# Kernel optimization log

Measured on AMD Instinct MI355X. Metric: run time of the kernel, lower is better.

The kernel has to match this reference:

```python
"""Hybrid diffusion / flow-matching backbone: DEPTH layers over latent tokens with a context prefix.

Each layer: adaLN-modulated pre-RMSNorm -> three parallel token mixers fed by one combined input
projection (multi-head latent attention, bidirectional chunked gated linear attention,
bidirectional chunkwise retention) -> per-branch projections to D_MODEL merged by per-channel
sigmoid gates -> output projection -> adaLN-gated residual; then adaLN-modulated pre-RMSNorm ->
gated MLP with a width-3 depthwise convolution -> adaLN-gated residual.
Context tokens pass through the same weights, are modulated by c_ctx and read only context;
latent tokens read all context tokens and all latent tokens (no causal masking).

Inputs: x (BATCH, SEQ, D_MODEL), c (BATCH, D_MODEL), ctx (BATCH, CTX_LEN, D_MODEL),
c_ctx (D_MODEL,), per-layer weights stacked on a leading DEPTH axis.
Output: latent stream (BATCH, SEQ, D_MODEL).
"""
import jax
import jax.numpy as jnp
from jax import lax

D_MODEL = 1024
BATCH = 4
SEQ = 8192
DEPTH = 2

CTX_LEN = 256
GRID_W = 64
N_BRANCH = 3
BRANCH_W = 512
MLA_HEADS = 8
MLA_NOPE = 64
MLA_ROPE = 32
MLA_QK = MLA_NOPE + MLA_ROPE
MLA_V = BRANCH_W // MLA_HEADS
MLA_Q_LORA = 256
MLA_KV_LORA = 128
GLA_HEADS = 4
GLA_DK = (D_MODEL // 2) // GLA_HEADS
GLA_DV = BRANCH_W // GLA_HEADS
GLA_GATE_RANK = 16
GLA_GATE_NORMALIZER = 16.0
RET_HEADS = 4
RET_DK = BRANCH_W // RET_HEADS
RET_DV = BRANCH_W // RET_HEADS
D_FF = 2816
CONV_W = 3
CHUNK = 64
Q_BLOCK = 128
ROPE_THETA = 10000.0
RET_THETA = 10000.0
EPS = 1e-6
F32 = jnp.float32

IN_LAYOUT = (
    ('mla_q', MLA_Q_LORA),
    ('mla_kv', MLA_KV_LORA),
    ('mla_kr', MLA_ROPE),
    ('gla_q', GLA_HEADS * GLA_DK),
    ('gla_k', GLA_HEADS * GLA_DK),
    ('gla_v', GLA_HEADS * GLA_DV),
    ('gla_g', GLA_HEADS * GLA_DV),
    ('gla_rf', GLA_GATE_RANK),
    ('gla_rb', GLA_GATE_RANK),
    ('ret_q', RET_HEADS * RET_DK),
    ('ret_k', RET_HEADS * RET_DK),
    ('ret_v', RET_HEADS * RET_DV),
    ('ret_g', RET_HEADS * RET_DV),
    ('gate_mla', D_MODEL),
    ('gate_gla', D_MODEL),
    ('gate_ret', D_MODEL),
)
N_IN = sum(width for _, width in IN_LAYOUT)
CTX_SIDE = ('mla_kv', 'mla_kr', 'gla_k', 'gla_v', 'gla_rf', 'gla_rb', 'ret_k', 'ret_v')
QUERY_SIDE = ('mla_q', 'gla_q', 'gla_g', 'ret_q', 'ret_g', 'gate_mla', 'gate_gla', 'gate_ret')


def rms_norm(x, w=None):
    x32 = x.astype(F32)
    y = x32 * lax.rsqrt(jnp.mean(x32 * x32, axis=-1, keepdims=True) + EPS)
    if w is not None:
        y = y * w.astype(F32)
    return y.astype(x.dtype)


def modulate(x, shift, scale):
    return x * (1 + scale) + shift


def split_heads(t, n_heads):
    b, s, _ = t.shape
    return t.reshape(b, s, n_heads, -1).transpose(0, 2, 1, 3)


def merge_heads(t):
    b, h, s, d = t.shape
    return t.transpose(0, 2, 1, 3).reshape(b, s, h * d)


def in_proj(a, w, names):
    out, start = {}, 0
    for name, width in IN_LAYOUT:
        if name in names:
            out[name] = a @ w[:, start:start + width]
        start += width
    return out


def rope_tables(pos, dim, theta):
    inv = theta ** (-jnp.arange(dim // 2, dtype=F32) * 2.0 / dim)
    ang = pos.astype(F32)[:, None] * inv[None, :]
    return jnp.cos(ang), jnp.sin(ang)


def retention_tables(pos):
    inv = 1.0 / (RET_THETA ** jnp.linspace(0.0, 1.0, RET_DK // 2, dtype=F32))
    ang = pos.astype(F32)[:, None] * inv[None, :]
    return jnp.cos(ang), jnp.sin(ang)


def rotate_half(x, cos, sin):
    n = x.shape[-1] // 2
    x1, x2 = x[..., :n], x[..., n:]
    return jnp.concatenate([x1 * cos - x2 * sin, x1 * sin + x2 * cos], axis=-1).astype(x.dtype)


def axial_rope(x, tabs):
    cos_r, sin_r, cos_c, sin_c = tabs
    half = x.shape[-1] // 2
    return jnp.concatenate([rotate_half(x[..., :half], cos_r, sin_r),
                            rotate_half(x[..., half:], cos_c, sin_c)], axis=-1)


def mla_rope(t, tabs):
    if tabs is None:
        return t
    return jnp.concatenate([t[..., :MLA_NOPE], axial_rope(t[..., MLA_NOPE:], tabs)], axis=-1)


def mla_queries(cq, q_norm_a, w_qb, q_norm, tabs):
    q = split_heads(rms_norm(cq, q_norm_a) @ w_qb, MLA_HEADS)
    return mla_rope(rms_norm(q, q_norm), tabs)


def mla_keys_values(ckv, kr, kv_norm_a, w_kvb, k_norm, tabs):
    kv = split_heads(rms_norm(ckv, kv_norm_a) @ w_kvb, MLA_HEADS)
    b, h, t, _ = kv.shape
    k_rope = jnp.broadcast_to(kr[:, None], (b, h, t, MLA_ROPE))
    k = rms_norm(jnp.concatenate([kv[..., :MLA_NOPE], k_rope], axis=-1), k_norm)
    return mla_rope(k, tabs), kv[..., MLA_NOPE:]


def attend(q, k, v):
    s = jnp.einsum('bhqd,bhkd->bhqk', q, k, preferred_element_type=F32) * (MLA_QK ** -0.5)
    p = jax.nn.softmax(s, axis=-1).astype(v.dtype)
    return jnp.einsum('bhqk,bhkd->bhqd', p, v)


def blocked_attend(q, k, v):
    b, h, s, d = q.shape
    qb = jnp.moveaxis(q.reshape(b, h, s // Q_BLOCK, Q_BLOCK, d), 2, 0)
    ob = lax.map(lambda qi: attend(qi, k, v), qb)
    return jnp.moveaxis(ob, 0, 2).reshape(b, h, s, v.shape[-1])


def chunk_mask(inclusive):
    idx = jnp.arange(CHUNK)
    return idx[:, None] >= idx[None, :] if inclusive else idx[:, None] > idx[None, :]


def gla_chunk_scan(q, k, v, log_a, s0, inclusive):
    b_, h, t, dk = k.shape
    dv = v.shape[-1]
    n = t // CHUNK
    kc = k.reshape(b_, h, n, CHUNK, dk).astype(F32)
    vc = v.reshape(b_, h, n, CHUNK, dv).astype(F32)
    cum = jnp.cumsum(log_a.reshape(b_, h, n, CHUNK, dk).astype(F32), axis=3)
    cum_last = cum[:, :, :, -1]
    inc = jnp.einsum('bhnjd,bhnjv->bhndv', kc * jnp.exp(cum_last[:, :, :, None] - cum), vc)

    def step(s, xs):
        decay, u = xs
        return decay[..., None] * s + u, s

    s_final, s_start = lax.scan(step, s0, (jnp.moveaxis(jnp.exp(cum_last), 2, 0), jnp.moveaxis(inc, 2, 0)))
    if q is None:
        return None, s_final
    s_start = jnp.moveaxis(s_start, 0, 2)
    q_dec = q.reshape(b_, h, n, CHUNK, dk).astype(F32) * jnp.exp(cum)
    att = jnp.einsum('bhnid,bhnjd->bhnij', q_dec, kc * jnp.exp(-cum))
    att = jnp.where(chunk_mask(inclusive), att, 0.0)
    o = jnp.einsum('bhnij,bhnjv->bhniv', att, vc) + jnp.einsum('bhnid,bhndv->bhniv', q_dec, s_start)
    return o.reshape(b_, h, t, dv).astype(v.dtype), s_final


def ret_chunk_scan(q, k, v, log_g, s0, inclusive):
    b_, h, t, dk = k.shape
    dv = v.shape[-1]
    n = t // CHUNK
    idx = jnp.arange(CHUNK, dtype=F32)
    lg = log_g.astype(F32)
    kc = k.reshape(b_, h, n, CHUNK, dk).astype(F32)
    vc = v.reshape(b_, h, n, CHUNK, dv).astype(F32)
    zeta = jnp.exp((CHUNK - 1 - idx)[None, :] * lg[:, None])
    inc = jnp.einsum('bhnjd,bhnjv->bhndv', kc * zeta[None, :, None, :, None], vc)
    g_chunk = jnp.exp(CHUNK * lg)[None, :, None, None]

    def step(s, u):
        return g_chunk * s + u, s

    s_final, s_start = lax.scan(step, s0, jnp.moveaxis(inc, 2, 0))
    if q is None:
        return None, s_final
    s_start = jnp.moveaxis(s_start, 0, 2)
    mask = chunk_mask(inclusive)
    rel = jnp.where(mask, idx[:, None] - idx[None, :], 0.0)
    dmat = jnp.where(mask[None], jnp.exp(rel[None] * lg[:, None, None]), 0.0)
    xi = jnp.exp((idx + 1.0)[None, :] * lg[:, None])
    qc = q.reshape(b_, h, n, CHUNK, dk).astype(F32)
    att = jnp.einsum('bhnid,bhnjd->bhnij', qc, kc) * dmat[None, :, None]
    o = (jnp.einsum('bhnij,bhnjv->bhniv', att, vc)
         + jnp.einsum('bhnid,bhndv->bhniv', qc, s_start) * xi[None, :, None, :, None])
    return o.reshape(b_, h, t, dv).astype(v.dtype), s_final


def scan_both_directions(chunk_fn, q, k, v, dec_f, dec_b, s_f, s_b, per_token_decay):
    rev = lambda t: None if t is None else jnp.flip(t, axis=2)
    o_f, s_f = chunk_fn(q, k, v, dec_f, s_f, True)
    o_b, s_b = chunk_fn(rev(q), rev(k), rev(v), rev(dec_b) if per_token_decay else dec_b, s_b, False)
    o = None if q is None else o_f + rev(o_b)
    return o, s_f, s_b


def gla_log_decay(r, w2, b):
    return jax.nn.log_sigmoid((r @ w2 + b).astype(F32)) / GLA_GATE_NORMALIZER


def gated_head_norm(o, g, w):
    return merge_heads(rms_norm(o, w)).astype(g.dtype) * jax.nn.silu(g)


def gated_merge(ys, gs, b_gate, w_branch, w_out):
    out = None
    for n in range(N_BRANCH):
        term = jax.nn.sigmoid(gs[n] + b_gate[n]) * (ys[n] @ w_branch[n])
        out = term if out is None else out + term
    return out @ w_out


def token_mixers(a, ac, need_ctx, lat_tabs, ret_lat_tabs, ret_ctx_tabs, w_in, b_gate,
                 mla_q_norm_a, mla_w_qb, mla_kv_norm_a, mla_w_kvb, mla_q_norm, mla_k_norm,
                 gla_w_gk2, gla_b_gk, gla_o_norm, ret_decay, w_branch, w_out):
    bsz = a.shape[0]
    p = in_proj(a, w_in, CTX_SIDE + QUERY_SIDE)
    pc = in_proj(ac, w_in, CTX_SIDE + QUERY_SIDE if need_ctx else CTX_SIDE)

    k_c, v_c = mla_keys_values(pc['mla_kv'], pc['mla_kr'], mla_kv_norm_a, mla_w_kvb, mla_k_norm, None)
    k_l, v_l = mla_keys_values(p['mla_kv'], p['mla_kr'], mla_kv_norm_a, mla_w_kvb, mla_k_norm, lat_tabs)
    q_l = mla_queries(p['mla_q'], mla_q_norm_a, mla_w_qb, mla_q_norm, lat_tabs)
    y_mla = merge_heads(blocked_attend(q_l, jnp.concatenate([k_c, k_l], axis=2),
                                       jnp.concatenate([v_c, v_l], axis=2)))

    def gla_inputs(z, with_q):
        q = split_heads(z['gla_q'], GLA_HEADS) * (GLA_DK ** -0.5) if with_q else None
        k = split_heads(z['gla_k'], GLA_HEADS)
        v = split_heads(z['gla_v'], GLA_HEADS)
        la_f = split_heads(gla_log_decay(z['gla_rf'], gla_w_gk2[0], gla_b_gk[0]), GLA_HEADS)
        la_b = split_heads(gla_log_decay(z['gla_rb'], gla_w_gk2[1], gla_b_gk[1]), GLA_HEADS)
        return q, k, v, la_f, la_b

    zg = jnp.zeros((bsz, GLA_HEADS, GLA_DK, GLA_DV), F32)
    o_gc, sg_f, sg_b = scan_both_directions(gla_chunk_scan, *gla_inputs(pc, need_ctx), zg, zg, True)
    o_gl, _, _ = scan_both_directions(gla_chunk_scan, *gla_inputs(p, True), sg_f, sg_b, True)
    y_gla = gated_head_norm(o_gl, p['gla_g'], gla_o_norm)

    log_g = -jnp.exp(ret_decay.astype(F32))

    def ret_inputs(z, tabs, with_q):
        q = rotate_half(split_heads(z['ret_q'], RET_HEADS), *tabs) if with_q else None
        k = rotate_half(split_heads(z['ret_k'], RET_HEADS), *tabs) * (RET_DK ** -0.5)
        v = split_heads(z['ret_v'], RET_HEADS)
        return q, k, v

    zr = jnp.zeros((bsz, RET_HEADS, RET_DK, RET_DV), F32)
    o_rc, sr_f, sr_b = scan_both_directions(ret_chunk_scan, *ret_inputs(pc, ret_ctx_tabs, need_ctx),
                                            log_g[0], log_g[1], zr, zr, False)
    o_rl, _, _ = scan_both_directions(ret_chunk_scan, *ret_inputs(p, ret_lat_tabs, True),
                                      log_g[0], log_g[1], sr_f, sr_b, False)
    y_ret = gated_head_norm(o_rl, p['ret_g'], None)

    y = gated_merge((y_mla, y_gla, y_ret), (p['gate_mla'], p['gate_gla'], p['gate_ret']),
                    b_gate, w_branch, w_out)
    if not need_ctx:
        return y, None
    q_c = mla_queries(pc['mla_q'], mla_q_norm_a, mla_w_qb, mla_q_norm, None)
    y_c = gated_merge((merge_heads(attend(q_c, k_c, v_c)),
                       gated_head_norm(o_gc, pc['gla_g'], gla_o_norm),
                       gated_head_norm(o_rc, pc['ret_g'], None)),
                      (pc['gate_mla'], pc['gate_gla'], pc['gate_ret']), b_gate, w_branch, w_out)
    return y, y_c


def conv_ffn(a, w_in, w_dw, b_dw, w_out):
    gate = a @ w_in[:, :D_FF]
    up = a @ w_in[:, D_FF:]
    gate = lax.conv_general_dilated(gate, w_dw[:, None, :], window_strides=(1,),
                                    padding=[(CONV_W // 2, CONV_W // 2)],
                                    dimension_numbers=('NWC', 'WIO', 'NWC'),
                                    feature_group_count=D_FF) + b_dw
    return (jax.nn.gelu(gate) * up) @ w_out


def setup_inputs(seed: int = 0) -> dict:
    key = jax.random.key(seed)
    ks = iter(jax.random.split(key, 32))

    def nrm(shape, scale):
        return scale * jax.random.normal(next(ks), shape, F32)

    def gain(shape):
        return 1.0 + nrm(shape, 0.02)

    L, D = DEPTH, D_MODEL
    ret_base = jnp.log(-jnp.log1p(-(2.0 ** (-5.0 - jnp.arange(RET_HEADS, dtype=F32)))))
    return {
        'x': nrm((BATCH, SEQ, D), 1.0),
        'c': nrm((BATCH, D), 1.0),
        'ctx': nrm((BATCH, CTX_LEN, D), 1.0),
        'c_ctx': nrm((D,), 1.0),
        'w_ada': nrm((L, D, 6 * D), 0.5 * D ** -0.5),
        'b_ada': nrm((L, 6 * D), 0.02),
        'norm1_w': gain((L, D)),
        'norm2_w': gain((L, D)),
        'w_in': nrm((L, D, N_IN), D ** -0.5),
        'b_gate': nrm((L, N_BRANCH, D), 0.02),
        'mla_q_norm_a': gain((L, MLA_Q_LORA)),
        'mla_w_qb': nrm((L, MLA_Q_LORA, MLA_HEADS * MLA_QK), MLA_Q_LORA ** -0.5),
        'mla_kv_norm_a': gain((L, MLA_KV_LORA)),
        'mla_w_kvb': nrm((L, MLA_KV_LORA, MLA_HEADS * (MLA_NOPE + MLA_V)), MLA_KV_LORA ** -0.5),
        'mla_q_norm': gain((L, MLA_QK)),
        'mla_k_norm': gain((L, MLA_QK)),
        'gla_w_gk2': nrm((L, 2, GLA_GATE_RANK, GLA_HEADS * GLA_DK), GLA_GATE_RANK ** -0.5),
        'gla_b_gk': nrm((L, 2, GLA_HEADS * GLA_DK), 0.1),
        'gla_o_norm': gain((L, GLA_DV)),
        'ret_decay': ret_base + nrm((L, 2, RET_HEADS), 0.01),
        'w_branch': nrm((L, N_BRANCH, BRANCH_W, D), BRANCH_W ** -0.5),
        'w_out': nrm((L, D, D), D ** -0.5),
        'w_ffn_in': nrm((L, D, 2 * D_FF), D ** -0.5),
        'w_dw': nrm((L, CONV_W, D_FF), CONV_W ** -0.5),
        'b_dw': nrm((L, D_FF), 0.02),
        'w_ffn_out': nrm((L, D_FF, D), D_FF ** -0.5),
    }


def reference(x, c, ctx, c_ctx, w_ada, b_ada, norm1_w, norm2_w, w_in, b_gate,
              mla_q_norm_a, mla_w_qb, mla_kv_norm_a, mla_w_kvb, mla_q_norm, mla_k_norm,
              gla_w_gk2, gla_b_gk, gla_o_norm, ret_decay, w_branch, w_out,
              w_ffn_in, w_dw, b_dw, w_ffn_out):
    seq = x.shape[1]
    ctx_len = ctx.shape[1]
    rows = seq // GRID_W
    row_pos = jnp.repeat(jnp.arange(rows), GRID_W)
    col_pos = jnp.tile(jnp.arange(GRID_W), rows)
    cos_r, sin_r = rope_tables(row_pos, MLA_ROPE // 2, ROPE_THETA)
    cos_c, sin_c = rope_tables(col_pos, MLA_ROPE // 2, ROPE_THETA)
    lat_tabs = (cos_r, sin_r, cos_c, sin_c)
    ret_ctx_tabs = retention_tables(jnp.arange(ctx_len))
    ret_lat_tabs = retention_tables(ctx_len + jnp.arange(seq))
    cond = jax.nn.silu(c)
    cond_c = jax.nn.silu(c_ctx)
    h, hc = x, ctx
    for l in range(DEPTH):
        need_ctx = l < DEPTH - 1
        mod = jnp.split((cond @ w_ada[l] + b_ada[l])[:, None, :], 6, axis=-1)
        mod_c = jnp.split(cond_c @ w_ada[l] + b_ada[l], 6, axis=-1)
        a = modulate(rms_norm(h, norm1_w[l]), mod[0], mod[1])
        ac = modulate(rms_norm(hc, norm1_w[l]), mod_c[0], mod_c[1])
        y, y_c = token_mixers(a, ac, need_ctx, lat_tabs, ret_lat_tabs, ret_ctx_tabs, w_in[l], b_gate[l],
                              mla_q_norm_a[l], mla_w_qb[l], mla_kv_norm_a[l], mla_w_kvb[l],
                              mla_q_norm[l], mla_k_norm[l], gla_w_gk2[l], gla_b_gk[l], gla_o_norm[l],
                              ret_decay[l], w_branch[l], w_out[l])
        h = h + mod[2] * y
        h = h + mod[5] * conv_ffn(modulate(rms_norm(h, norm2_w[l]), mod[3], mod[4]),
                                  w_ffn_in[l], w_dw[l], b_dw[l], w_ffn_out[l])
        if need_ctx:
            hc = hc + mod_c[2] * y_c
            hc = hc + mod_c[5] * conv_ffn(modulate(rms_norm(hc, norm2_w[l]), mod_c[3], mod_c[4]),
                                          w_ffn_in[l], w_dw[l], b_dw[l], w_ffn_out[l])
    return h
```

## Files before the change

### kernel.hip

```cpp
#include <hip/hip_runtime.h>
#include <hip/hip_bf16.h>
#include <hip/hip_cooperative_groups.h>
#include <cstdio>
#include <cstdint>
namespace cg = cooperative_groups;
#define DI __device__ __forceinline__
#define LAS __attribute__((address_space(3)))
namespace pg8 {
#define PG8_LAS __attribute__((address_space(3)))
typedef unsigned short bf16_t;
typedef short bf16x8 __attribute__((ext_vector_type(8)));
typedef float f32x4 __attribute__((ext_vector_type(4)));
typedef unsigned u32x4 __attribute__((ext_vector_type(4)));
constexpr int BM = 256, BK = 64, HALF = 128, HTB = HALF * BK * 2  , STAGE_BYTES = 8 * HTB, NXCD = 8, WGM = 8;

__host__ __device__ __forceinline__ int lds_byte(int r, int c) { const int st = (r >> 4) * 2 + (c >> 5), rr = r & 15, cc = c & 31, ob = rr * 64 + cc * 2; return st * 1024 + (ob ^ (((ob >> 9) & 1) << 5)); }
__host__ __device__ __forceinline__ void stage_rc(int b, int& R, int& C) { const int st = b / 1024, sb = b % 1024, swz = sb ^ (((sb >> 9) & 1) << 5); R = (st >> 1) * 16 + swz / 64; C = (st & 1) * 32 + (swz % 64) / 2; }
__host__ __device__ __forceinline__ int perm32(int rho) { const int n = rho >> 4, i = rho & 15; return 8 * (i >> 2) + 4 * n + (i & 3); }

struct Unit { int pm, pn; };
struct Gemm { const bf16_t* A; const bf16_t* Bt; int M, N, K, lda; };

struct StaticOrder {
    int nM, nN, nwg, G, c;
    __host__ __device__ void init(int M, int N, int G_, int c_) { nM = M / BM; nN = N / BM; nwg = nM * nN; G = G_; c = c_; }
    __host__ __device__ bool next(int i, Unit& u) const {
        const long L = (long)i * G + c; if (L >= nwg) return false;
        int wgid = (int)L; { const int q = nwg / NXCD, r = nwg % NXCD, xcd = wgid % NXCD, off = wgid / NXCD; wgid = (xcd < r ? xcd * (q + 1) : r * (q + 1) + (xcd - r) * q) + off; }
        const int nig = WGM * nN, gid = wgid / nig, fm = gid * WGM, gsz = (nM - fm) < WGM ? (nM - fm) : WGM;
        u.pm = fm + ((wgid % nig) % gsz); u.pn = (wgid % nig) / gsz; return true;
    }
    __device__ __forceinline__ void a_ready(const Unit&) const {}
    __device__ __forceinline__ void done(const Unit&) const {}
};

__device__ __forceinline__ unsigned cvt_pk_bf16(float lo, float hi) { unsigned r; asm volatile("v_cvt_pk_bf16_f32 %0, %1, %2" : "=v"(r) : "v"(lo), "v"(hi)); return r; }
template <class Epi, class Sched, bool ALIGN_EPI = false, bool SP2 = false>
__device__ __forceinline__ void gemm_phase(PG8_LAS unsigned char* lds, const Gemm g, const Sched& S, const Epi& E) {
    const int tid = threadIdx.x, wid = __builtin_amdgcn_readfirstlane(tid >> 6), lane = tid & 63, wr = wid >> 2, wc = wid & 3, fr = lane & 15, fq = lane >> 4;
    const int K = g.K, nt = K / BK;
    unsigned voffA[2], voffB[2];
#pragma unroll
    for (int i = 0; i < 2; ++i) { int R, C; stage_rc(tid * 16 + i * 8192, R, C); const int Rb = Epi::PERM ? ((R & ~31) + perm32(R & 31)) : R;
        voffA[i] = (unsigned)(R * g.lda + C) * 2u; voffB[i] = (unsigned)(Rb * K + C) * 2u; }
    const size_t kstep = (size_t)(BK * 2);
    const size_t hstep = (size_t)HALF * K * 2;
    const size_t tstep = 2 * hstep; const size_t hstepA = (size_t)HALF * g.lda * 2; const size_t tstepA = 2 * hstepA;
    const unsigned ldsw = (unsigned)wid * 1024u;
    const int aoff = lds_byte(wr * 64 + fr, fq * 8), boff = lds_byte(wc * 32 + fr, fq * 8);
#define PG8_SA(b, h) (((b) * 2 + (h)) * HTB)
#define PG8_SB(b, h) ((4 + (b) * 2 + (h)) * HTB)
#define PG8_STAGE(bufoff, gbase, voff) do { _Pragma("unroll") for (int _i = 0; _i < 2; ++_i) \
        __builtin_amdgcn_global_load_lds((const unsigned*)((const char*)(gbase) + (voff)[_i]), (PG8_LAS unsigned*)(lds + (bufoff) + ldsw + _i * 8192), 16, 0, 0); } while (0)
#define PG8_LDA(dst, b, h) do { _Pragma("unroll") for (int m = 0; m < 4; ++m) _Pragma("unroll") for (int k = 0; k < 2; ++k) dst[m][k] = *(const PG8_LAS bf16x8*)(lds + PG8_SA(b, h) + aoff + m * 2048 + k * 1024); } while (0)
#define PG8_LDB(dst, b, h) do { _Pragma("unroll") for (int n = 0; n < 2; ++n) _Pragma("unroll") for (int k = 0; k < 2; ++k) dst[n][k] = *(const PG8_LAS bf16x8*)(lds + PG8_SB(b, h) + boff + n * 2048 + k * 1024); } while (0)
#define PG8_MMA(ai, bj, At, Bt) do { __builtin_amdgcn_s_setprio(1); _Pragma("unroll") for (int m = 0; m < 4; ++m) _Pragma("unroll") for (int n = 0; n < 2; ++n) _Pragma("unroll") for (int k = 0; k < 2; ++k) \
        acc[ai][bj][m][n] = __builtin_amdgcn_mfma_f32_16x16x32_bf16(Bt[n][k], At[m][k], acc[ai][bj][m][n], 0, 0, 0); __builtin_amdgcn_s_setprio(0); } while (0)
#define PG8_WAIT_V(n) asm volatile("s_waitcnt vmcnt(" #n ")" ::: "memory")
#define PG8_WAIT_L(n) asm volatile("s_waitcnt lgkmcnt(" #n ")" ::: "memory")
#define PG8_BAR __builtin_amdgcn_s_barrier()
#define PG8_SCHED __builtin_amdgcn_sched_barrier(0)
    Unit cur, nxt; int ui = 0;
    if (!S.next(0, cur)) return;
    f32x4 acc[2][2][4][2];
#pragma unroll
    for (int a = 0; a < 2; ++a)
#pragma unroll
        for (int b = 0; b < 2; ++b)
#pragma unroll
            for (int m = 0; m < 4; ++m)
#pragma unroll
                for (int n = 0; n < 2; ++n) acc[a][b][m][n] = (f32x4){0.f, 0.f, 0.f, 0.f};
    bf16x8 At[4][2], B0[2][2], B1[2][2];
    const char* cA = (const char*)g.A + (size_t)cur.pm * tstepA; const char* cB = (const char*)g.Bt + (size_t)cur.pn * tstep;
    S.a_ready(cur);
    if constexpr (SP2) {
        PG8_STAGE(PG8_SB(0, 0), cB, voffB); PG8_STAGE(PG8_SB(0, 1), cB + hstep, voffB); PG8_STAGE(PG8_SA(0, 0), cA, voffA); PG8_STAGE(PG8_SA(0, 1), cA + hstepA, voffA);
        if (wr == 1) PG8_BAR;
        PG8_WAIT_V(2); PG8_BAR;
        PG8_STAGE(PG8_SB(1, 0), cB + kstep, voffB); PG8_STAGE(PG8_SA(1, 0), cA + kstep, voffA); PG8_STAGE(PG8_SB(1, 1), cB + hstep + kstep, voffB);
        PG8_WAIT_V(6); PG8_BAR;
    } else {
        PG8_STAGE(PG8_SB(0, 0), cB, voffB); PG8_STAGE(PG8_SA(0, 0), cA, voffA); PG8_STAGE(PG8_SB(0, 1), cB + hstep, voffB); PG8_STAGE(PG8_SA(0, 1), cA + hstepA, voffA);
        if (wr == 1) PG8_BAR;
        PG8_WAIT_V(4); PG8_BAR;
        PG8_STAGE(PG8_SB(1, 0), cB + kstep, voffB); PG8_STAGE(PG8_SA(1, 0), cA + kstep, voffA); PG8_STAGE(PG8_SB(1, 1), cB + hstep + kstep, voffB);
        PG8_WAIT_V(6); PG8_BAR;
    }
    for (;;) {
        const bool has_next = S.next(ui + 1, nxt);
        const char* nA = has_next ? (const char*)g.A + (size_t)nxt.pm * tstepA : cA; const char* nB = has_next ? (const char*)g.Bt + (size_t)nxt.pn * tstep : cB;
        for (int t = 0; t < nt; t += 2) {
            const bool last = (t == nt - 2);
            const char* a1 = cA + (size_t)(t + 1) * kstep;
            const char* a2 = last ? nA : cA + (size_t)(t + 2) * kstep; const char* b2 = last ? nB : cB + (size_t)(t + 2) * kstep;
            const char* a3 = a2 + kstep; const char* b3 = b2 + kstep;
            if (last && has_next) S.a_ready(nxt);
            if constexpr (SP2) {
            PG8_LDB(B0, 0, 0); PG8_LDB(B1, 0, 1); PG8_SCHED; PG8_LDA(At, 0, 0); PG8_STAGE(PG8_SA(1, 1), a1 + hstepA, voffA);
            PG8_WAIT_V(8); PG8_WAIT_L(0); PG8_BAR; PG8_MMA(0, 0, At, B0); PG8_MMA(0, 1, At, B1); PG8_BAR; PG8_SCHED;
            PG8_LDA(At, 0, 1); PG8_STAGE(PG8_SB(0, 0), b2, voffB); PG8_STAGE(PG8_SB(0, 1), b2 + hstep, voffB); PG8_STAGE(PG8_SA(0, 0), a2, voffA);
            PG8_WAIT_V(8); PG8_WAIT_L(0); PG8_BAR; PG8_MMA(1, 0, At, B0); PG8_MMA(1, 1, At, B1); PG8_BAR; PG8_SCHED;
            PG8_LDB(B0, 1, 0); PG8_LDB(B1, 1, 1); PG8_SCHED; PG8_LDA(At, 1, 0); PG8_STAGE(PG8_SA(0, 1), a2 + hstepA, voffA);
            PG8_WAIT_V(8); PG8_WAIT_L(0); PG8_BAR; PG8_MMA(0, 0, At, B0); PG8_MMA(0, 1, At, B1); PG8_BAR; PG8_SCHED;
            PG8_LDA(At, 1, 1); PG8_STAGE(PG8_SB(1, 0), b3, voffB); PG8_STAGE(PG8_SB(1, 1), b3 + hstep, voffB); PG8_STAGE(PG8_SA(1, 0), a3, voffA);
            PG8_WAIT_V(8); PG8_WAIT_L(0); PG8_BAR; PG8_MMA(1, 0, At, B0); PG8_MMA(1, 1, At, B1); PG8_BAR; PG8_SCHED;
            } else {
            PG8_LDB(B0, 0, 0); PG8_SCHED; PG8_LDA(At, 0, 0); PG8_STAGE(PG8_SA(1, 1), a1 + hstepA, voffA);
            PG8_WAIT_L(8); PG8_BAR; PG8_WAIT_L(0); PG8_MMA(0, 0, At, B0); PG8_BAR; PG8_SCHED;
            PG8_LDB(B1, 0, 1); PG8_STAGE(PG8_SB(0, 0), b2, voffB);
            PG8_BAR; PG8_WAIT_L(0); PG8_MMA(0, 1, At, B1); PG8_BAR;
            PG8_LDA(At, 0, 1); PG8_STAGE(PG8_SA(0, 0), a2, voffA);
            PG8_BAR; PG8_WAIT_L(0); PG8_MMA(1, 0, At, B0); PG8_BAR; PG8_SCHED;
            PG8_STAGE(PG8_SB(0, 1), b2 + hstep, voffB);
            PG8_WAIT_V(6); PG8_BAR; PG8_MMA(1, 1, At, B1); PG8_BAR;
            PG8_LDB(B0, 1, 0); PG8_SCHED; PG8_LDA(At, 1, 0); PG8_STAGE(PG8_SA(0, 1), a2 + hstepA, voffA);
            PG8_WAIT_L(8); PG8_BAR; PG8_WAIT_L(0); PG8_MMA(0, 0, At, B0); PG8_BAR; PG8_SCHED;
            PG8_LDB(B1, 1, 1); PG8_STAGE(PG8_SB(1, 0), b3, voffB);
            PG8_BAR; PG8_WAIT_L(0); PG8_MMA(0, 1, At, B1); PG8_BAR;
            PG8_LDA(At, 1, 1); PG8_STAGE(PG8_SA(1, 0), a3, voffA);
            PG8_BAR; PG8_WAIT_L(0); PG8_MMA(1, 0, At, B0); PG8_BAR; PG8_SCHED;
            PG8_STAGE(PG8_SB(1, 1), b3 + hstep, voffB);
            PG8_WAIT_V(6); PG8_BAR; PG8_MMA(1, 1, At, B1); PG8_BAR;
            }
        }
        if constexpr (ALIGN_EPI) { if (wr == 0) PG8_BAR; }
        if constexpr (!Epi::AFTER_DRAIN) { E(acc, cur, wr, wc, fr, fq); S.done(cur); }
        if (!has_next) break;
#pragma unroll
        for (int a = 0; a < 2; ++a)
#pragma unroll
            for (int b = 0; b < 2; ++b)
#pragma unroll
                for (int m = 0; m < 4; ++m)
#pragma unroll
                    for (int n = 0; n < 2; ++n) acc[a][b][m][n] = (f32x4){0.f, 0.f, 0.f, 0.f};
        cur = nxt; cA = nA; cB = nB; ++ui;
        if constexpr (ALIGN_EPI) { if (wr == 1) PG8_BAR; }
    }
    PG8_WAIT_V(0);
    if constexpr (!ALIGN_EPI) { if (wr == 0) PG8_BAR; }
    PG8_BAR;
    if constexpr (Epi::AFTER_DRAIN) { E.fused(acc, cur, wr, wc, fr, fq, lds, wid, lane); S.done(cur); }
#undef PG8_SA
#undef PG8_SB
#undef PG8_STAGE
#undef PG8_LDA
#undef PG8_LDB
#undef PG8_MMA
#undef PG8_WAIT_V
#undef PG8_WAIT_L
#undef PG8_BAR
#undef PG8_SCHED
}
}

typedef unsigned short bf16_t;
typedef short bf16x8 __attribute__((ext_vector_type(8)));
typedef short s16x4 __attribute__((ext_vector_type(4)));
typedef float f32x4 __attribute__((ext_vector_type(4)));
typedef float f32x2 __attribute__((ext_vector_type(2)));
typedef float f32x16 __attribute__((ext_vector_type(16)));
typedef unsigned u32x4 __attribute__((ext_vector_type(4)));
typedef unsigned u32x2 __attribute__((ext_vector_type(2)));

constexpr int DM = 1024, NB = 4, SEQ = 8192, CTX = 256, TL = NB * SEQ, TC = NB * CTX, TA = TL + TC;
constexpr int DFF = 2816, NIN = 7616;
constexpr float EPS = 1e-6f;
constexpr int NTHREADS = 512, NWAVES = 8;

constexpr size_t al256(size_t x) { return (x + 255) / 256 * 256; }
constexpr size_t WS_MOD = 0;
constexpr size_t WS_PAR = al256(WS_MOD + (size_t)2 * 5 * 6144 * 4);
constexpr size_t WS_BAR = al256(WS_PAR + (size_t)1024 * 256);
constexpr size_t WS_ROPE = al256(WS_BAR + (size_t)3456 * 4);
constexpr size_t WS_ROT = al256(WS_ROPE + (size_t)192 * 8 * 8);
constexpr size_t WS_HC  = al256(WS_ROT + (size_t)8448 * 64 * 8);
constexpr size_t WS_WT  = al256(WS_HC + (size_t)TC * DM * 4);
constexpr size_t WT_IN = 0, WT_QB = WT_IN + (size_t)7680 * 1024, WT_KVB = WT_QB + (size_t)768 * 256, WT_BR = WT_KVB + (size_t)1024 * 128,
                 WT_OUT = WT_BR + (size_t)3 * 1024 * 512, WT_MIX_END = WT_OUT + (size_t)1024 * 1024;
constexpr size_t WT_F1 = 0, WT_F2 = (size_t)5632 * 1024, WT_FFN_END = WT_F2 + (size_t)1024 * 2816;
constexpr size_t WT_ELEMS = WT_MIX_END > WT_FFN_END ? WT_MIX_END : WT_FFN_END;
constexpr size_t WS_A   = al256(WS_WT + WT_ELEMS * 2);
constexpr size_t WS_SM  = al256(WS_A + (size_t)TA * 1024 * 2);
constexpr size_t WS_Q   = al256(WS_SM + (size_t)TA * 512 * 2);
constexpr size_t WS_R4  = al256(WS_Q + (size_t)TA * 768 * 2);
constexpr size_t WS_K   = WS_R4;
constexpr size_t WS_V   = al256(WS_K + (size_t)TA * 768 * 2);
constexpr size_t WS_OF  = al256(WS_R4 + (size_t)TA * 3072 * 2);
constexpr size_t WS_OB  = al256(WS_OF + (size_t)TA * 1024 * 2);
constexpr size_t WS_END_MIX = al256(WS_OB + (size_t)TA * 1024 * 2);
constexpr size_t WS_G   = WS_SM;
constexpr size_t WS_U   = al256(WS_G + (size_t)TA * DFF * 2);
constexpr size_t WS_END_FFN = al256(WS_U + (size_t)132 * 6 * DFF * 4);
constexpr size_t WS_NEED = WS_END_MIX > WS_END_FFN ? WS_END_MIX : WS_END_FFN;
static_assert(WS_V + (size_t)TA * 512 * 2 <= WS_OF, "K/V overlay must fit in R4");

constexpr int LDS_BYTES = 148 * 1024;
constexpr int LDS_BARW = LDS_BYTES - 16;

struct Params { const float* in[26]; float* out; unsigned char* ws; int ph_lo, ph_hi; };
enum { I_X = 0, I_C, I_CTX, I_CCTX, I_WADA, I_BADA, I_N1W, I_N2W, I_WIN, I_BGATE, I_QNA, I_WQB, I_KVNA, I_WKVB, I_QN, I_KN, I_GK2, I_BGK, I_GON, I_RDEC, I_WBR, I_WOUT, I_WF1, I_WDW, I_BDW, I_WF2 };

DI float bflo(unsigned w) { return __uint_as_float(w << 16); }
DI float bfhi(unsigned w) { return __uint_as_float(w & 0xffff0000u); }
DI float bf2f(bf16_t x) { return __uint_as_float((unsigned)x << 16); }
DI unsigned pk2(float lo, float hi) { unsigned r; asm volatile("v_cvt_pk_bf16_f32 %0, %1, %2" : "=v"(r) : "v"(lo), "v"(hi)); return r; }
DI bf16_t f2bf(float x) { return (bf16_t)(pk2(x, 0.f) & 0xffffu); }
DI float wave_sum(float v) {
#pragma unroll
    for (int o = 1; o < 64; o <<= 1) v += __shfl_xor(v, o);
    return v;
}
DI float sigmoidf_(float x) { return 1.f / (1.f + __expf(-x)); }
DI void unpack8(u32x4 w, float* f) { f[0] = bflo(w.x); f[1] = bfhi(w.x); f[2] = bflo(w.y); f[3] = bfhi(w.y); f[4] = bflo(w.z); f[5] = bfhi(w.z); f[6] = bflo(w.w); f[7] = bfhi(w.w); }
DI u32x4 pack8(const float* f) { u32x4 w; w.x = pk2(f[0], f[1]); w.y = pk2(f[2], f[3]); w.z = pk2(f[4], f[5]); w.w = pk2(f[6], f[7]); return w; }

DI void rowinfo(int m, int& b, int& pos, int& isctx) {
    if (m < TL) { b = m >> 13; pos = m & 8191; isctx = 0; } else { const int j = m - TL; b = j >> 8; pos = j & 255; isctx = 1; }
}

DI void phase_prologue(const Params& P, LAS unsigned char* lds) {
    const int tid = threadIdx.x, wave = tid >> 6, lane = tid & 63;
    LAS float* cond = (LAS float*)lds;
    LAS float* part = cond + 5 * 1024;
    const float* c = P.in[I_C]; const float* cc = P.in[I_CCTX];
    for (int i = tid; i < 5 * 1024; i += NTHREADS) { const int r = i >> 10, k = i & 1023; const float v = r < 4 ? c[r * 1024 + k] : cc[k]; cond[i] = v / (1.f + expf(-v)); }
    __syncthreads();
    float* MOD = (float*)(P.ws + WS_MOD);
    for (int item = blockIdx.x; item < 192; item += gridDim.x) {
        const int l = item / 96, j0 = (item % 96) * 64;
        const float* W = P.in[I_WADA] + (size_t)l * 1024 * 6144 + j0 + lane;
        float a0 = 0.f, a1 = 0.f, a2 = 0.f, a3 = 0.f, a4 = 0.f;
#pragma unroll 16
        for (int k = wave * 128; k < wave * 128 + 128; ++k) {
            const float w = W[(size_t)k * 6144];
            a0 += cond[k] * w; a1 += cond[1024 + k] * w; a2 += cond[2048 + k] * w; a3 += cond[3072 + k] * w; a4 += cond[4096 + k] * w;
        }
        part[(wave * 5 + 0) * 64 + lane] = a0; part[(wave * 5 + 1) * 64 + lane] = a1; part[(wave * 5 + 2) * 64 + lane] = a2;
        part[(wave * 5 + 3) * 64 + lane] = a3; part[(wave * 5 + 4) * 64 + lane] = a4;
        __syncthreads();
        if (tid < 320) { const int r = tid >> 6; float s = 0.f;
            for (int w = 0; w < 8; ++w) s += part[(w * 5 + r) * 64 + lane];
            MOD[(size_t)(l * 5 + r) * 6144 + j0 + lane] = s + P.in[I_BADA][l * 6144 + j0 + lane]; }
        __syncthreads();
    }
    { f32x2* ROPE = (f32x2*)(P.ws + WS_ROPE);
      for (int i = blockIdx.x * NTHREADS + tid; i < 192 * 8; i += gridDim.x * NTHREADS) { const int p = i >> 3, f = i & 7; const float pos = (float)(p < 128 ? p : p - 128);
          const float inv = powf(10000.0f, -(float)f * 0.125f); float s, co; sincosf(pos * inv, &s, &co); ROPE[i] = (f32x2){co, s}; } }
    f32x2* ROT = (f32x2*)(P.ws + WS_ROT);
    for (int i = blockIdx.x * NTHREADS + tid; i < 8448 * 64; i += gridDim.x * NTHREADS) {
        const int pos = i >> 6, j = i & 63;
        const float inv = 1.0f / powf(10000.0f, (float)j / 63.0f);
        const float ang = (float)pos * inv; float s, co; sincosf(ang, &s, &co);
        ROT[i] = (f32x2){co, s};
    }
}

DI int wmap(int id, int n) {
    switch (id) {
    case 1: if (n < 416) return n; if (n < 448) return 2464 + (n - 416); return -1;
    case 2: { if (n < 1536) return 416 + n;
              if (n < 2560) { const int base = n < 2048 ? 2496 : 3008; const int j = (n - 1536) & 511; const int hh = j >> 7, v = j & 127, g = v >> 3, e = v & 7;
                              const int d = e < 4 ? 4 * g + e : 64 + 4 * g + (e - 4); return base + hh * 128 + d; }
              return 3520 + (n - 2560); }
    case 3: if (n < 512) return 1952 + n; if (n < 1024) return 4032 + (n - 512); return 4544 + (n - 1024);
    case 4: if (n < 512) return (n >> 6) * 96 + (n & 63); { const int j = n - 512; return (j >> 5) * 96 + 64 + (j & 31); }
    case 5: if (n < 512) return (n >> 6) * 128 + (n & 63); { const int j = n - 512; return (j >> 6) * 128 + 64 + (j & 63); }
    case 6: { const int pn = n >> 8, bj = (n >> 7) & 1, j = n & 127; return bj * 2816 + 128 * pn + j; }
    default: return n;
    }
}
struct TJob { const float* W; int K, Nsrc; bf16_t* WT; int ndst, map_id; const float* kscale; };
DI void transpose_job(const TJob& J, LAS float* scr, int gw, int ngw, int lane) {
    const int nblk = J.ndst / 32, nitems = (J.K / 64) * nblk;
    for (int item = gw; item < nitems; item += ngw) {
        const int kb = item / nblk, nb = item % nblk, k0 = 64 * kb, n0 = 32 * nb;
        const int src = wmap(J.map_id, n0 + (lane & 31));
        float tv[32];
#pragma unroll
        for (int i = 0; i < 32; ++i) { const int kk = 2 * i + (lane >> 5); tv[i] = src >= 0 ? J.W[(size_t)(k0 + kk) * J.Nsrc + src] : 0.f; }
        if (J.kscale) {
#pragma unroll
            for (int i = 0; i < 32; ++i) tv[i] *= J.kscale[k0 + 2 * i + (lane >> 5)]; }
#pragma unroll
        for (int i = 0; i < 32; ++i) scr[(2 * i + (lane >> 5)) * 33 + (lane & 31)] = tv[i];
        asm volatile("s_waitcnt lgkmcnt(0)" ::: "memory");
        const int c = lane & 7;
#pragma unroll
        for (int j = 0; j < 4; ++j) { const int n = (lane >> 3) + 8 * j; const LAS float* s = scr + (8 * c) * 33 + n;
            u32x4 o; o.x = pk2(s[0 * 33], s[1 * 33]); o.y = pk2(s[2 * 33], s[3 * 33]); o.z = pk2(s[4 * 33], s[5 * 33]); o.w = pk2(s[6 * 33], s[7 * 33]);
            *(u32x4*)(J.WT + (size_t)(n0 + n) * J.K + k0 + 8 * c) = o; }
        asm volatile("s_waitcnt lgkmcnt(0)" ::: "memory");
    }
}
DI void phase_wconv_mixer(const Params& P, int l, LAS unsigned char* lds) {
    const int tid = threadIdx.x, wave = tid >> 6, lane = tid & 63, gw = blockIdx.x * NWAVES + wave, ngw = gridDim.x * NWAVES;
    LAS float* scr = (LAS float*)lds + wave * (64 * 33);
    bf16_t* WT = (bf16_t*)(P.ws + WS_WT);
    const float* win = P.in[I_WIN] + (size_t)l * 1024 * NIN;
    TJob j;
    j = TJob{win, 1024, NIN, WT + WT_IN, 512, 1, nullptr}; transpose_job(j, scr, gw, ngw, lane);
    j = TJob{win, 1024, NIN, WT + WT_IN + (size_t)512 * 1024, 3072, 2, nullptr}; transpose_job(j, scr, gw, ngw, lane);
    j = TJob{win, 1024, NIN, WT + WT_IN + (size_t)3584 * 1024, 4096, 3, nullptr}; transpose_job(j, scr, gw, ngw, lane);
    j = TJob{P.in[I_WQB] + (size_t)l * 256 * 768, 256, 768, WT + WT_QB, 768, 4, P.in[I_QNA] + l * 256}; transpose_job(j, scr, gw, ngw, lane);
    j = TJob{P.in[I_WKVB] + (size_t)l * 128 * 1024, 128, 1024, WT + WT_KVB, 1024, 5, P.in[I_KVNA] + l * 128}; transpose_job(j, scr, gw, ngw, lane);
    for (int n = 0; n < 3; ++n) { j = TJob{P.in[I_WBR] + ((size_t)l * 3 + n) * 512 * 1024, 512, 1024, WT + WT_BR + (size_t)n * 1024 * 512, 1024, 0, nullptr}; transpose_job(j, scr, gw, ngw, lane); }
    j = TJob{P.in[I_WOUT] + (size_t)l * 1024 * 1024, 1024, 1024, WT + WT_OUT, 1024, 0, nullptr}; transpose_job(j, scr, gw, ngw, lane);
}
DI void phase_wconv_ffn(const Params& P, int l, LAS unsigned char* lds) {
    const int tid = threadIdx.x, wave = tid >> 6, lane = tid & 63, gw = blockIdx.x * NWAVES + wave, ngw = gridDim.x * NWAVES;
    LAS float* scr = (LAS float*)lds + wave * (64 * 33);
    bf16_t* WT = (bf16_t*)(P.ws + WS_WT);
    TJob j;
    j = TJob{P.in[I_WF1] + (size_t)l * 1024 * 5632, 1024, 5632, WT + WT_F1, 5632, 6, nullptr}; transpose_job(j, scr, gw, ngw, lane);
    j = TJob{P.in[I_WF2] + (size_t)l * 2816 * 1024, 2816, 1024, WT + WT_F2, 1024, 0, nullptr}; transpose_job(j, scr, gw, ngw, lane);
}

DI void phase_norm(const float* __restrict__ hl, const float* __restrict__ hc, const float* __restrict__ nw, const float* __restrict__ MODl, int ishift, int iscale, bf16_t* __restrict__ A, int nrows) {
    const int tid = threadIdx.x, wave = tid >> 6, lane = tid & 63, gw = blockIdx.x * NWAVES + wave, ngw = gridDim.x * NWAVES;
    f32x4 nx[4];
#define NLOAD(dst, m_) do { const float* xr_ = (m_) >= TL ? hc + (size_t)((m_) - TL) * DM : hl + (size_t)(m_) * DM; \
        _Pragma("unroll") for (int j = 0; j < 4; ++j) dst[j] = *(const f32x4*)(xr_ + 4 * lane + 256 * j); } while (0)
    if (gw < nrows) NLOAD(nx, gw);
    for (int m = gw; m < nrows; m += ngw) {
        f32x4 v[4];
#pragma unroll
        for (int j = 0; j < 4; ++j) v[j] = nx[j];
        if (m + ngw < nrows) NLOAD(nx, m + ngw);
        int b, pos, isctx; rowinfo(m, b, pos, isctx);
        const float* mod = MODl + (size_t)(isctx ? 4 : b) * 6144;
        float ss = 0.f;
#pragma unroll
        for (int j = 0; j < 4; ++j) ss += (v[j].x * v[j].x + v[j].y * v[j].y) + (v[j].z * v[j].z + v[j].w * v[j].w);
        const float rstd = rsqrtf(wave_sum(ss) * (1.f / DM) + EPS);
#pragma unroll
        for (int j = 0; j < 4; ++j) { const int c = 4 * lane + 256 * j;
            const f32x4 w = *(const f32x4*)(nw + c), sh = *(const f32x4*)(mod + ishift * 1024 + c), sc = *(const f32x4*)(mod + iscale * 1024 + c);
            const f32x4 y = v[j] * rstd * w * (sc + 1.f) + sh;
            u32x2 o; o.x = pk2(y.x, y.y); o.y = pk2(y.z, y.w);
            *(u32x2*)(A + (size_t)m * DM + c) = o; }
    }
#undef NLOAD
}
#include <cstdlib>
#include <vector>

#define XB_TMO      128
#define XB_XCNT(j)  (256  + 64 * (j))
#define XB_XSUB(j)  (1280 + 64 * (j))
#define XB_XGEN(j)  (2304 + 64 * (j))
#define XB_TOP      3328
#define XB_TOPGEN   3392
#define XCD_BAR_WORDS 3456
#define XB_SPIN_CAP (1u << 18)

__device__ __forceinline__ unsigned xb_ld(unsigned* p)              { return __hip_atomic_load(p, __ATOMIC_RELAXED, __HIP_MEMORY_SCOPE_AGENT); }
__device__ __forceinline__ unsigned xb_add(unsigned* p, unsigned v) { return __hip_atomic_fetch_add(p, v, __ATOMIC_RELAXED, __HIP_MEMORY_SCOPE_AGENT); }
__device__ __forceinline__ unsigned xb_xcc_id() { return (unsigned)__builtin_amdgcn_s_getreg((3 << 11) | 20) & 0xFu; }
#define XB_SPIN(cond, bar) do { unsigned _sp = 0; while (cond) { __builtin_amdgcn_s_sleep(1); \
    if ((++_sp & 255u) == 0u) { if (xb_ld(&(bar)[XB_TMO])) break; if (_sp > XB_SPIN_CAP) { atomicAdd(&(bar)[XB_TMO], 1u); break; } } } } while (0)

struct XcdBarrier {
    unsigned* bar; unsigned x;
    volatile LAS unsigned* st;
};

__device__ __forceinline__ XcdBarrier xcd_barrier_post(unsigned* bar, volatile LAS unsigned* st) {
    XcdBarrier b; b.bar = bar; b.x = xb_xcc_id(); b.st = st;
    if (threadIdx.x == 0) (void)xb_add(&bar[XB_XCNT(b.x)], 1u);
    return b;
}
__device__ __forceinline__ void xcd_barrier_complete(unsigned* bar, unsigned x, unsigned& nloc, unsigned& nx) {
    const unsigned G = gridDim.x * gridDim.y * gridDim.z;
    unsigned sum, cnt, mine, sp = 0u;
    for (;;) {
        sum = 0u; cnt = 0u; mine = 0u;
#pragma unroll
        for (unsigned j = 0; j < 16; ++j) { const unsigned c = xb_ld(&bar[XB_XCNT(j)]); sum += c; cnt += (c > 0u) ? 1u : 0u; mine = (j == x) ? c : mine; }
        if (sum == G) break;
        __builtin_amdgcn_s_sleep(1);
        if ((++sp & 255u) == 0u) { if (xb_ld(&bar[XB_TMO])) break; if (sp > XB_SPIN_CAP) { atomicAdd(&bar[XB_TMO], 1u); break; } }
    }
    nloc = mine > 0u ? mine : 1u; nx = cnt > 0u ? cnt : 1u;
}

__device__ __forceinline__ void xcd_barrier(const XcdBarrier& b) {
    asm volatile("s_waitcnt vmcnt(0)" ::: "memory");
    __syncthreads();
    if (threadIdx.x == 0) {
        unsigned* bar = b.bar;
        __builtin_amdgcn_s_waitcnt(0);
        unsigned nloc = b.st[0], nx = b.st[1];
        if (nloc == 0u) { xcd_barrier_complete(bar, b.x, nloc, nx); b.st[0] = nloc; b.st[1] = nx; }
        const unsigned old = xb_add(&bar[XB_XSUB(b.x)], 1u);
        const unsigned gen = old / nloc;
        if (old + 1u == (gen + 1u) * nloc) {
            __builtin_amdgcn_fence(__ATOMIC_RELEASE, "agent");
            asm volatile("s_waitcnt vmcnt(0)" ::: "memory");
            const unsigned og = xb_add(&bar[XB_TOP], 1u);
            const unsigned tg = og / nx;
            if (og + 1u == (tg + 1u) * nx) xb_add(&bar[XB_TOPGEN], 1u);
            else XB_SPIN(xb_ld(&bar[XB_TOPGEN]) == tg, bar);
            __builtin_amdgcn_fence(__ATOMIC_ACQUIRE, "agent");
            xb_add(&bar[XB_XGEN(b.x)], 1u);
            asm volatile("s_waitcnt vmcnt(0)" ::: "memory");
        } else {
            XB_SPIN(xb_ld(&bar[XB_XGEN(b.x)]) == gen, bar);
            __builtin_amdgcn_fence(__ATOMIC_ACQUIRE, "agent");
            asm volatile("s_waitcnt vmcnt(0)" ::: "memory");
        }
    }
    __syncthreads();
}

enum { EM_PLAIN = 0, EM_KV, EM_BIG, EM_GATES, EM_BRANCH, EM_RES, EM_FFNIN };
template <int MODE> struct Epi {
    static constexpr bool PERM = true, AFTER_DRAIN = false;
    bf16_t* O0; int ld0; bf16_t* O1; int ld1;
    const bf16_t* Gsrc;
    const float* fa;
    const float* hin_l; const float* hin_c; float* hout_l; float* hout_c;
    int ipar;
    DI void emit(int row, int col, f32x4 v0, f32x4 v1) const {
        float f[8] = {v0[0], v0[1], v0[2], v0[3], v1[0], v1[1], v1[2], v1[3]};
        if (MODE == EM_PLAIN) {
            *(u32x4*)(O0 + (size_t)row * ld0 + col) = pack8(f);
        } else if (MODE == EM_KV) {
            if (col < 512) *(u32x4*)(O0 + (size_t)row * 768 + col) = pack8(f);
            else           *(u32x4*)(O1 + (size_t)row * 512 + (col - 512)) = pack8(f);
        } else if (MODE == EM_FFNIN) {
            if (col < DFF) *(u32x4*)(O0 + (size_t)row * DFF + col) = pack8(f);
            else           *(u32x4*)(O1 + (size_t)row * DFF + (col - DFF)) = pack8(f);
        } else if (MODE == EM_BIG) {
            const float QS = 0.08838834764831845f;
            if (col < 512) { for (int i = 0; i < 8; ++i) f[i] *= QS; }
            else if (col >= 1536 && col < 2560) {
                int b, pos, isctx; rowinfo(row, b, pos, isctx);
                const int sp = isctx ? pos : CTX + pos;
                const int g = ((col - 1536) & 127) >> 3;
                const f32x2* rot = (const f32x2*)fa + (size_t)sp * 64 + 4 * g;
                const float sc = col >= 2048 ? QS : 1.f;
#pragma unroll
                for (int e = 0; e < 4; ++e) { const f32x2 cs = rot[e]; const float x1 = f[e], x2 = f[4 + e];
                    f[e] = (x1 * cs.x - x2 * cs.y) * sc; f[4 + e] = (x1 * cs.y + x2 * cs.x) * sc; }
            }
            *(u32x4*)(O0 + (size_t)row * 3072 + col) = pack8(f);
        } else if (MODE == EM_GATES) {
            if (col < 1024) {
                bf16_t* p = O1 + (size_t)row * 1024 + col; float on[8]; unpack8(*(const u32x4*)p, on);
#pragma unroll
                for (int i = 0; i < 8; ++i) f[i] = on[i] * f[i] * sigmoidf_(f[i]);
                *(u32x4*)p = pack8(f);
            } else {
                const int cc = col - 1024; const f32x4 b0 = *(const f32x4*)(fa + cc), b1 = *(const f32x4*)(fa + cc + 4);
                const float bb[8] = {b0[0], b0[1], b0[2], b0[3], b1[0], b1[1], b1[2], b1[3]};
#pragma unroll
                for (int i = 0; i < 8; ++i) f[i] = sigmoidf_(f[i] + bb[i]);
                *(u32x4*)(O0 + (size_t)row * 3072 + cc) = pack8(f);
            }
        } else if (MODE == EM_BRANCH) {
            float g[8]; unpack8(*(const u32x4*)(Gsrc + (size_t)row * 3072 + col), g);
            bf16_t* p = O0 + (size_t)row * 1024 + col;
            if (ipar > 0) { float pr[8]; unpack8(*(const u32x4*)p, pr);
#pragma unroll
                for (int i = 0; i < 8; ++i) f[i] = pr[i] + g[i] * f[i]; }
            else {
#pragma unroll
                for (int i = 0; i < 8; ++i) f[i] = g[i] * f[i]; }
            *(u32x4*)p = pack8(f);
        } else if (MODE == EM_RES) {
            int b, pos, isctx; rowinfo(row, b, pos, isctx);
            const float* hi_ = isctx ? hin_c + (size_t)(row - TL) * DM : hin_l + (size_t)row * DM;
            float* ho_ = isctx ? hout_c + (size_t)(row - TL) * DM : hout_l + (size_t)row * DM;
            const float* mod = fa + (size_t)(isctx ? 4 : b) * 6144 + ipar * 1024 + col;
            const f32x4 m0 = *(const f32x4*)mod, m1 = *(const f32x4*)(mod + 4);
            const f32x4 h0 = *(const f32x4*)(hi_ + col), h1 = *(const f32x4*)(hi_ + col + 4);
            *(f32x4*)(ho_ + col) = h0 + m0 * v0; *(f32x4*)(ho_ + col + 4) = h1 + m1 * v1;
        }
    }
    DI void operator()(const pg8::f32x4 (&acc)[2][2][4][2], const pg8::Unit& u, int wr, int wc, int fr, int fq) const {
#pragma unroll
        for (int ai = 0; ai < 2; ++ai)
#pragma unroll
            for (int m = 0; m < 4; ++m) { const int row = u.pm * 256 + ai * 128 + wr * 64 + m * 16 + fr;
#pragma unroll
                for (int bj = 0; bj < 2; ++bj) { const int col = u.pn * 256 + bj * 128 + wc * 32 + 8 * fq;
                    emit(row, col, acc[ai][bj][m][0], acc[ai][bj][m][1]); } }
    }
};

DI float dpp_ror1(float x) { return __int_as_float(__builtin_amdgcn_update_dpp(0, __float_as_int(x), 0x121, 0xf, 0xf, false)); }
DI float dpp_ror15(float x) { return __int_as_float(__builtin_amdgcn_update_dpp(0, __float_as_int(x), 0x12F, 0xf, 0xf, false)); }
DI float gelu_gate(float x, float u) { const float t2 = 1.5957691216057308f * (x + 0.044715f * x * x * x); return x / (1.f + __expf(-t2)) * u; }
struct EpiFfnConv {
    static constexpr bool PERM = true, AFTER_DRAIN = false;
    bf16_t* ACT; float* HALO; const float* wdw; const float* bdw; LAS float* X;
    DI void operator()(const pg8::f32x4 (&acc)[2][2][4][2], const pg8::Unit& u, int wr, int wc, int fr, int fq) const {
        const int ch = 128 * u.pn + 32 * wc + 8 * fq, xc = 32 * wc + 8 * fq;
        float w0[8], w1[8], w2[8], bb[8];
#pragma unroll
        for (int k = 0; k < 8; ++k) { w0[k] = wdw[ch + k]; w1[k] = wdw[DFF + ch + k]; w2[k] = wdw[2 * DFF + ch + k]; bb[k] = bdw[ch + k]; }
#pragma unroll
        for (int ai = 0; ai < 2; ++ai) {
            if (fr == 0) {
#pragma unroll
                for (int k = 0; k < 8; ++k) X[((ai * 2 + wr) * 2 + 0) * 128 + xc + k] = acc[ai][0][0][k >> 2][k & 3]; }
            if (fr == 15) {
#pragma unroll
                for (int k = 0; k < 8; ++k) X[((ai * 2 + wr) * 2 + 1) * 128 + xc + k] = acc[ai][0][3][k >> 2][k & 3]; }
        }
        asm volatile("s_waitcnt lgkmcnt(0)" ::: "memory"); __builtin_amdgcn_s_barrier(); asm volatile("" ::: "memory");
        const bool first_tile_row_is_seq_start = (u.pm >= TL / 256) || ((u.pm & 31) == 0);
        const bool last_tile_row_is_seq_end = (u.pm >= TL / 256) || ((u.pm & 31) == 31);
#pragma unroll
        for (int ai = 0; ai < 2; ++ai) {
            float top[8], bot[8];
            { const int tsel = wr == 1 ? ((ai * 2 + 0) * 2 + 1) : ((0 * 2 + 1) * 2 + 1);
              const bool tval = (wr == 1) || (ai == 1);
              const int bsel = wr == 0 ? ((ai * 2 + 1) * 2 + 0) : ((1 * 2 + 0) * 2 + 0);
              const bool bval = (wr == 0) || (ai == 0);
#pragma unroll
              for (int k = 0; k < 8; ++k) { top[k] = tval ? X[tsel * 128 + xc + k] : 0.f; bot[k] = bval ? X[bsel * 128 + xc + k] : 0.f; } }
#pragma unroll
            for (int m = 0; m < 4; ++m) {
                const int row = u.pm * 256 + ai * 128 + wr * 64 + m * 16 + fr;
                float o[8], xs[8];
#pragma unroll
                for (int k = 0; k < 8; ++k) {
                    const float g = acc[ai][0][m][k >> 2][k & 3], up = acc[ai][1][m][k >> 2][k & 3];
                    const float pa = dpp_ror1(g);
                    const float pb = m > 0 ? dpp_ror1(acc[ai][0][m > 0 ? m - 1 : 0][k >> 2][k & 3]) : top[k];
                    const float na = dpp_ror15(g);
                    const float nb = m < 3 ? dpp_ror15(acc[ai][0][m < 3 ? m + 1 : 3][k >> 2][k & 3]) : bot[k];
                    const float gp = fr > 0 ? pa : pb, gn = fr < 15 ? na : nb;
                    const float x = w0[k] * gp + w1[k] * g + w2[k] * gn + bb[k];
                    xs[k] = x; o[k] = gelu_gate(x, up);
                }
                *(u32x4*)(ACT + (size_t)row * DFF + ch) = pack8(o);
                if (ai == 0 && m == 0 && wr == 0 && fr == 0 && !first_tile_row_is_seq_start) { float* h = HALO + ((size_t)u.pm * 6 + 0) * DFF + ch;
#pragma unroll
                    for (int k = 0; k < 8; ++k) { h[k] = acc[0][0][0][k >> 2][k & 3]; h[DFF + k] = xs[k]; h[2 * DFF + k] = acc[0][1][0][k >> 2][k & 3]; } }
                if (ai == 1 && m == 3 && wr == 1 && fr == 15 && !last_tile_row_is_seq_end) { float* h = HALO + ((size_t)u.pm * 6 + 3) * DFF + ch;
#pragma unroll
                    for (int k = 0; k < 8; ++k) { h[k] = acc[1][0][3][k >> 2][k & 3]; h[DFF + k] = xs[k]; h[2 * DFF + k] = acc[1][1][3][k >> 2][k & 3]; } }
            }
        }
    }
};
DI void phase_convfix(const Params& P, int l) {
    bf16_t* ACT = (bf16_t*)(P.ws + WS_G); const float* HALO = (const float*)(P.ws + WS_U);
    const float* wdw = P.in[I_WDW] + (size_t)l * 3 * DFF; const float* bdw = P.in[I_BDW] + (size_t)l * DFF; (void)bdw;
    const int total = 127 * DFF;
    for (int i = blockIdx.x * NTHREADS + threadIdx.x; i < total; i += gridDim.x * NTHREADS) {
        const int pm = i / DFF, c = i - pm * DFF;
        if ((pm & 31) == 31) continue;
        const float* hl = HALO + ((size_t)pm * 6 + 3) * DFF + c; const float* hf = HALO + ((size_t)(pm + 1) * 6 + 0) * DFF + c;
        const float g_last = hl[0], x_last = hl[DFF], u_last = hl[2 * DFF], g_first = hf[0], x_first = hf[DFF], u_first = hf[2 * DFF];
        ACT[(size_t)(pm * 256 + 255) * DFF + c] = f2bf(gelu_gate(x_last + wdw[2 * DFF + c] * g_first, u_last));
        ACT[(size_t)(pm * 256 + 256) * DFF + c] = f2bf(gelu_gate(x_first + wdw[c] * g_last, u_first));
    }
}
template <int MODE>
DI void run_gemm(LAS unsigned char* lds, const bf16_t* A, int lda, const bf16_t* Bt, int M, int N, int K, const Epi<MODE>& E) {
    int Kop = K; if (K < 512) asm volatile("" : "+s"(Kop));
    pg8::Gemm g{A, Bt, M, N, Kop, lda}; pg8::StaticOrder S; S.init(M, N, (int)gridDim.x, (int)blockIdx.x);
    pg8::gemm_phase<Epi<MODE>, pg8::StaticOrder, true, true>((PG8_LAS unsigned char*)lds, g, S, E);
}
DI void run_gemm_ffnconv(LAS unsigned char* lds, const bf16_t* A, const bf16_t* Bt, int M, const EpiFfnConv& E) {
    pg8::Gemm g{A, Bt, M, 5632, 1024, 1024}; pg8::StaticOrder S; S.init(M, 5632, (int)gridDim.x, (int)blockIdx.x);
    pg8::gemm_phase<EpiFfnConv, pg8::StaticOrder, true, true>((PG8_LAS unsigned char*)lds, g, S, E);
}

DI void phase_qkpost(const Params& P, int l) {
    const int tid = threadIdx.x, wave = tid >> 6, lane = tid & 63, gw = blockIdx.x * NWAVES + wave, ngw = gridDim.x * NWAVES;
    const bf16_t* __restrict__ SM = (const bf16_t*)(P.ws + WS_SM); bf16_t* __restrict__ Q = (bf16_t*)(P.ws + WS_Q); bf16_t* __restrict__ K = (bf16_t*)(P.ws + WS_K); bf16_t* __restrict__ V = (bf16_t*)(P.ws + WS_V);
    const f32x2* __restrict__ ROPE = (const f32x2*)(P.ws + WS_ROPE);
    const float* qn = P.in[I_QN] + l * 96; const float* kn = P.in[I_KN] + l * 96;
    const int s = lane & 7, h = lane >> 3;
    float qnw[12], knw[12];
#pragma unroll
    for (int i = 0; i < 8; ++i) { qnw[i] = qn[8 * s + i]; knw[i] = kn[8 * s + i]; }
#pragma unroll
    for (int i = 0; i < 4; ++i) { qnw[8 + i] = qn[64 + 4 * s + i]; knw[8 + i] = kn[64 + 4 * s + i]; }
    const bool second = (s & 2) != 0;
    u32x2 n_cq, n_kr, n_qr; unsigned n_ckv; u32x4 n_qn, n_kn, n_v;
#define QLOAD(m_) do { const bf16_t* sm_ = SM + (size_t)(m_) * 512; n_cq = *(const u32x2*)(sm_ + 4 * lane); n_ckv = *(const unsigned*)(sm_ + 256 + 2 * lane); n_kr = *(const u32x2*)(sm_ + 384 + 4 * s); \
        n_qn = *(const u32x4*)(Q + (size_t)(m_) * 768 + 64 * h + 8 * s); n_qr = *(const u32x2*)(Q + (size_t)(m_) * 768 + 512 + 32 * h + 4 * s); \
        n_kn = *(const u32x4*)(K + (size_t)(m_) * 768 + 64 * h + 8 * s); n_v = *(const u32x4*)(V + (size_t)(m_) * 512 + 8 * lane); } while (0)
    if (gw < TA) QLOAD(gw);
    for (int m = gw; m < TA; m += ngw) {
        const u32x2 cq = n_cq, krr = n_kr, qrr = n_qr; const unsigned ckv = n_ckv; const u32x4 qnn = n_qn, knn = n_kn, vraw = n_v;
        if (m + ngw < TA) QLOAD(m + ngw);
        int b, pos, isctx; rowinfo(m, b, pos, isctx);
        float a0 = bflo(cq.x), a1 = bfhi(cq.x), a2 = bflo(cq.y), a3 = bfhi(cq.y), c0 = bflo(ckv), c1 = bfhi(ckv);
        const float s_q = rsqrtf(wave_sum(a0 * a0 + a1 * a1 + a2 * a2 + a3 * a3) * (1.f / 256.f) + EPS);
        const float s_kv = rsqrtf(wave_sum(c0 * c0 + c1 * c1) * (1.f / 128.f) + EPS);
        float cs[4], sn[4];
        if (!isctx) { const f32x2* rp = ROPE + ((s < 4) ? (pos >> 6) : 128 + (pos & 63)) * 8 + 4 * (s & 1);
#pragma unroll
            for (int e = 0; e < 4; ++e) { const f32x2 t = rp[e]; cs[e] = t.x; sn[e] = t.y; } }
        else {
#pragma unroll
            for (int e = 0; e < 4; ++e) { cs[e] = 1.f; sn[e] = 0.f; } }
        {
            bf16_t* qp = Q + (size_t)m * 768;
            float z[12]; unpack8(qnn, z);
            z[8] = bflo(qrr.x); z[9] = bfhi(qrr.x); z[10] = bflo(qrr.y); z[11] = bfhi(qrr.y);
            float ss = 0.f;
#pragma unroll
            for (int i = 0; i < 12; ++i) { z[i] *= s_q; ss += z[i] * z[i]; }
            ss += __shfl_xor(ss, 1); ss += __shfl_xor(ss, 2); ss += __shfl_xor(ss, 4);
            const float r = rsqrtf(ss * (1.f / 96.f) + EPS);
#pragma unroll
            for (int i = 0; i < 12; ++i) z[i] *= r * qnw[i];
#pragma unroll
            for (int e = 0; e < 4; ++e) { const float mine = z[8 + e], other = __shfl_xor(mine, 2);
                z[8 + e] = second ? (other * sn[e] + mine * cs[e]) : (mine * cs[e] - other * sn[e]); }
            *(u32x4*)(qp + 64 * h + 8 * s) = pack8(z);
            u32x2 o; o.x = pk2(z[8], z[9]); o.y = pk2(z[10], z[11]); *(u32x2*)(qp + 512 + 32 * h + 4 * s) = o;
        }
        {
            bf16_t* kp = K + (size_t)m * 768;
            float z[12]; unpack8(knn, z);
#pragma unroll
            for (int i = 0; i < 8; ++i) z[i] *= s_kv;
            z[8] = bflo(krr.x); z[9] = bfhi(krr.x); z[10] = bflo(krr.y); z[11] = bfhi(krr.y);
            float ss = 0.f;
#pragma unroll
            for (int i = 0; i < 12; ++i) ss += z[i] * z[i];
            ss += __shfl_xor(ss, 1); ss += __shfl_xor(ss, 2); ss += __shfl_xor(ss, 4);
            const float r = rsqrtf(ss * (1.f / 96.f) + EPS);
#pragma unroll
            for (int i = 0; i < 12; ++i) z[i] *= r * knw[i];
#pragma unroll
            for (int e = 0; e < 4; ++e) { const float mine = z[8 + e], other = __shfl_xor(mine, 2);
                z[8 + e] = second ? (other * sn[e] + mine * cs[e]) : (mine * cs[e] - other * sn[e]); }
            *(u32x4*)(kp + 64 * h + 8 * s) = pack8(z);
            u32x2 o; o.x = pk2(z[8], z[9]); o.y = pk2(z[10], z[11]); *(u32x2*)(kp + 512 + 32 * h + 4 * s) = o;
            float vv[8]; unpack8(vraw, vv);
#pragma unroll
            for (int i = 0; i < 8; ++i) vv[i] *= s_kv;
            *(u32x4*)(V + (size_t)m * 512 + 8 * lane) = pack8(vv);
        }
    }
#undef QLOAD
}

DI void phase_scanpost(const Params& P, int l, int nrows) {
    const int tid = threadIdx.x, wave = tid >> 6, lane = tid & 63, gw = blockIdx.x * NWAVES + wave, ngw = gridDim.x * NWAVES;
    bf16_t* __restrict__ OF = (bf16_t*)(P.ws + WS_OF); const bf16_t* __restrict__ OB = (const bf16_t*)(P.ws + WS_OB);
    const float* gw_ = P.in[I_GON] + l * 128;
    const int sub = lane & 7, hd = lane >> 3;
    float w[16];
#pragma unroll
    for (int i = 0; i < 16; ++i) w[i] = hd < 4 ? gw_[16 * sub + i] : 1.f;
    u32x4 nf0, nf1, nb0, nb1;
#define PLOAD(m_) do { const bf16_t* pf_ = OF + (size_t)(m_) * 1024 + 16 * lane; const bf16_t* pb_ = OB + (size_t)(m_) * 1024 + 16 * lane; \
        nf0 = *(const u32x4*)pf_; nf1 = *(const u32x4*)(pf_ + 8); nb0 = *(const u32x4*)pb_; nb1 = *(const u32x4*)(pb_ + 8); } while (0)
    if (gw < nrows) PLOAD(gw);
    for (int m = gw; m < nrows; m += ngw) {
        float a[16], bq[16];
        unpack8(nf0, a); unpack8(nf1, a + 8); unpack8(nb0, bq); unpack8(nb1, bq + 8);
        if (m + ngw < nrows) PLOAD(m + ngw);
        float ss = 0.f;
#pragma unroll
        for (int i = 0; i < 16; ++i) { a[i] += bq[i]; ss += a[i] * a[i]; }
        ss += __shfl_xor(ss, 1); ss += __shfl_xor(ss, 2); ss += __shfl_xor(ss, 4);
        const float r = rsqrtf(ss * (1.f / 128.f) + EPS);
#pragma unroll
        for (int i = 0; i < 16; ++i) a[i] *= r * w[i];
        bf16_t* pf = OF + (size_t)m * 1024 + 16 * lane;
        *(u32x4*)pf = pack8(a); *(u32x4*)(pf + 8) = pack8(a + 8);
    }
#undef PLOAD
}

DI void phase_conv(const Params& P, int l, int nrows) {
    const bf16_t* __restrict__ G = (const bf16_t*)(P.ws + WS_G); bf16_t* __restrict__ U = (bf16_t*)(P.ws + WS_U);
    const float* __restrict__ wdw = P.in[I_WDW] + (size_t)l * 3 * DFF; const float* __restrict__ bdw = P.in[I_BDW] + (size_t)l * DFF;
    const int total = (nrows / 4) * 352;
    for (int i = blockIdx.x * NTHREADS + threadIdx.x; i < total; i += gridDim.x * NTHREADS) {
        const int quad = i / 352, c = (i - quad * 352) * 8, m0 = quad * 4;
        int b, pos, isctx; rowinfo(m0, b, pos, isctx);
        const int last = isctx ? CTX - 1 : SEQ - 1;
        u32x4 g[6], u[4];
#pragma unroll
        for (int r = 0; r < 4; ++r) { g[r + 1] = *(const u32x4*)(G + (size_t)(m0 + r) * DFF + c); u[r] = *(const u32x4*)(U + (size_t)(m0 + r) * DFF + c); }
        g[0] = pos > 0 ? *(const u32x4*)(G + (size_t)(m0 - 1) * DFF + c) : (u32x4){0u, 0u, 0u, 0u};
        g[5] = pos + 3 < last ? *(const u32x4*)(G + (size_t)(m0 + 4) * DFF + c) : (u32x4){0u, 0u, 0u, 0u};
        float w0[8], w1[8], w2[8], bb[8];
#pragma unroll
        for (int k = 0; k < 8; ++k) { w0[k] = wdw[c + k]; w1[k] = wdw[DFF + c + k]; w2[k] = wdw[2 * DFF + c + k]; bb[k] = bdw[c + k]; }
#pragma unroll
        for (int r = 0; r < 4; ++r) {
            float a0[8], a1[8], a2[8], uu[8], o[8];
            unpack8(g[r], a0); unpack8(g[r + 1], a1); unpack8(g[r + 2], a2); unpack8(u[r], uu);
#pragma unroll
            for (int k = 0; k < 8; ++k) {
                const float x = w0[k] * a0[k] + w1[k] * a1[k] + w2[k] * a2[k] + bb[k];
                const float t2 = 1.5957691216057308f * (x + 0.044715f * x * x * x);
                o[k] = x / (1.f + __expf(-t2)) * uu[k];
            }
            *(u32x4*)(U + (size_t)(m0 + r) * DFF + c) = pack8(o);
        }
    }
}

namespace att {
constexpr int NW = 8, QBLK = 32, KVBLK = 64;
constexpr float SCALE = 0.10206207261596575f;
constexpr float THR = 8.f;
constexpr int SHM_V = 64 * 128 * 2, SHM_K = 64 * 256, SHM_ATTN = 2 * SHM_V + 2 * SHM_K + NW * 64 * 4;
#define KSWZ(row, colB) ((row) * 256 + ((colB) ^ (((row) & 7) << 4)))
#define SBAR() __builtin_amdgcn_sched_barrier(0)
DI int crow(int r, int hi) { return (r & 3) + 8 * (r >> 2) + 4 * hi; }
DI unsigned cvtpk(float lo, float hi) { unsigned r; asm volatile("v_cvt_pk_bf16_f32 %0, %1, %2" : "=v"(r) : "v"(lo), "v"(hi)); return r; }
DI bf16x8 ld8(const bf16_t* p) { return *reinterpret_cast<const bf16x8*>(p); }

DI void partialSM(f32x16& p0, f32x16& p1, float& m_reg, float& mn, float& alpha) {
  constexpr float C = SCALE * 1.4426950408889634f;
  float pmax = p0[0]; for (int r = 1; r < 16; ++r) pmax = fmaxf(pmax, p0[r]); for (int r = 0; r < 16; ++r) pmax = fmaxf(pmax, p1[r]);
  { auto rr = __builtin_amdgcn_permlane32_swap(__float_as_uint(pmax), __float_as_uint(pmax), false, false);
    pmax = fmaxf(__uint_as_float(rr[0]), __uint_as_float(rr[1])); }
  if (__builtin_expect(__all(pmax - m_reg <= THR / SCALE), 1)) { mn = m_reg; alpha = 1.f; }
  else { mn = fmaxf(m_reg, pmax); alpha = __builtin_amdgcn_exp2f((m_reg - mn) * C); m_reg = mn; }
  float mnC = -mn * C;
  for (int r = 0; r < 16; ++r) p0[r] = fmaf(p0[r], C, mnC); for (int r = 0; r < 16; ++r) p1[r] = fmaf(p1[r], C, mnC);
  for (int r = 0; r < 16; ++r) p0[r] = __builtin_amdgcn_exp2f(p0[r]);
}
DI void finishSM(f32x16& p0, f32x16& p1, float alpha, float& l_reg, bf16x8& pa0, bf16x8& pa1, bf16x8& pa2, bf16x8& pa3) {
  for (int r = 0; r < 16; ++r) p1[r] = __builtin_amdgcn_exp2f(p1[r]);
  float ps = 0; for (int r = 0; r < 16; ++r) ps += p0[r]; for (int r = 0; r < 16; ++r) ps += p1[r];
  { auto rr = __builtin_amdgcn_permlane32_swap(__float_as_uint(ps), __float_as_uint(ps), false, false);
    ps = __uint_as_float(rr[0]) + __uint_as_float(rr[1]); }
  l_reg = l_reg * alpha + ps;
#define PK4(P, BASE, OUT) do { unsigned a0 = cvtpk(P[BASE + 0], P[BASE + 1]), a1 = cvtpk(P[BASE + 2], P[BASE + 3]);   \
    unsigned b0 = cvtpk(P[BASE + 4], P[BASE + 5]), b1 = cvtpk(P[BASE + 6], P[BASE + 7]);                              \
    auto r0 = __builtin_amdgcn_permlane32_swap(a0, b0, false, false); auto r1 = __builtin_amdgcn_permlane32_swap(a1, b1, false, false); \
    u32x4 w = {r0[0], r1[0], r0[1], r1[1]}; OUT = *reinterpret_cast<bf16x8*>(&w); } while (0)
  PK4(p0, 0, pa0); PK4(p0, 8, pa1); PK4(p1, 0, pa2); PK4(p1, 8, pa3);
#undef PK4
}
DI void qkt(f32x16& p0, f32x16& p1, const char* Ks, const bf16x8* qr, int r32, int hi) {
  p0 = f32x16{}; p1 = f32x16{};
#pragma unroll
  for (int d0 = 0; d0 < 6; ++d0) { int cb = (d0 * 16 + hi * 8) * 2;
    bf16x8 b0 = *reinterpret_cast<const bf16x8*>(Ks + KSWZ(r32, cb));
    bf16x8 b1 = *reinterpret_cast<const bf16x8*>(Ks + KSWZ(32 + r32, cb));
    p0 = __builtin_amdgcn_mfma_f32_32x32x16_bf16(b0, qr[d0], p0, 0, 0, 0);
    p1 = __builtin_amdgcn_mfma_f32_32x32x16_bf16(b1, qr[d0], p1, 0, 0, 0); }
}
DI int v_st(int k, int c) { const int kk = (k & ~0xC) | ((k & 4) << 1) | ((k & 8) >> 1); return ((kk >> 3) * 4 + (c >> 5)) * 512 + ((kk & 7) * 32 + (c & 31)) * 2; }
DI int v_rd_base(int lane) { return ((lane & 3) << 3) | (((lane >> 2) & 3) << 6) | (((lane >> 4) & 1) << 5) | (((lane >> 5) & 1) << 8); }
constexpr int v_rd_off(int d0, int ks, int half) { return d0 * 512 + ks * 4096 + half * 2048; }
template <int OFF> DI s16x4 tr_read(int vb) {
  s16x4 r; asm volatile("ds_read_b64_tr_b16 %0, %1 offset:%2" : "=&v"(r) : "v"(vb), "i"(OFF) : "memory"); return r;
}
template <int D0> DI void pv_one(f32x16& od, int vb, bf16x8 pa0, bf16x8 pa1, bf16x8 pa2, bf16x8 pa3) {
  const s16x4 l0 = tr_read<v_rd_off(D0, 0, 0)>(vb), h0 = tr_read<v_rd_off(D0, 0, 1)>(vb), l1 = tr_read<v_rd_off(D0, 1, 0)>(vb), h1 = tr_read<v_rd_off(D0, 1, 1)>(vb);
  const s16x4 l2 = tr_read<v_rd_off(D0, 2, 0)>(vb), h2 = tr_read<v_rd_off(D0, 2, 1)>(vb), l3 = tr_read<v_rd_off(D0, 3, 0)>(vb), h3 = tr_read<v_rd_off(D0, 3, 1)>(vb);
  asm volatile("s_waitcnt lgkmcnt(0)" ::: "memory"); SBAR();
#define PK(L, H) (bf16x8){L[0], L[1], L[2], L[3], H[0], H[1], H[2], H[3]}
  od = __builtin_amdgcn_mfma_f32_32x32x16_bf16(pa0, PK(l0, h0), od, 0, 0, 0);
  od = __builtin_amdgcn_mfma_f32_32x32x16_bf16(pa1, PK(l1, h1), od, 0, 0, 0);
  od = __builtin_amdgcn_mfma_f32_32x32x16_bf16(pa2, PK(l2, h2), od, 0, 0, 0);
  od = __builtin_amdgcn_mfma_f32_32x32x16_bf16(pa3, PK(l3, h3), od, 0, 0, 0);
#undef PK
}
DI void pv_d0(f32x16* o, int vb, bf16x8 pa0, bf16x8 pa1, bf16x8 pa2, bf16x8 pa3) {
  pv_one<0>(o[0], vb, pa0, pa1, pa2, pa3); pv_one<1>(o[1], vb, pa0, pa1, pa2, pa3);
}

DI void attn_unit(const bf16_t* Qg, bf16_t* Og, int ldo, const bf16_t* Kg, const bf16_t* Vg, int qrow0, int h, int ctxrow0, int latrow0, int NT, char* lds) {
  const int tid = threadIdx.x, wid = tid >> 6, lane = tid & 63, r32 = lane & 31, hi = lane >> 5;
  char* V_lds = lds; char* K_lds = lds + 2 * SHM_V;
  float* ws = (float*)(lds + 2 * SHM_V + 2 * SHM_K) + wid * 64; float* li_l = ws; float* al_l = ws + 32;
  float m_reg = -1e30f, l_reg = 0; f32x16 o[2] = {}; bf16x8 qr[6];
  const bf16_t* Qw = Qg + (size_t)(qrow0 + wid * QBLK + r32) * 768;
#pragma unroll
  for (int d0 = 0; d0 < 6; ++d0) qr[d0] = ld8(Qw + (d0 < 4 ? 64 * h + 16 * d0 + 8 * hi : 512 + 32 * h + 16 * (d0 - 4) + 8 * hi));
  const int vr = tid >> 3, vc = tid & 7, vst = v_st(vr, 8 * vc), vcol = 64 * h + 8 * vc;
  const int c0 = tid, c1 = 512 + (tid & 255);
  const int kr0 = c0 / 12, kc0 = c0 % 12, kr1 = c1 / 12, kc1 = c1 % 12;
  const int kcol0 = kc0 < 8 ? 64 * h + 8 * kc0 : 512 + 32 * h + 8 * (kc0 - 8), kcol1 = kc1 < 8 ? 64 * h + 8 * kc1 : 512 + 32 * h + 8 * (kc1 - 8);
  const int kst0 = KSWZ(kr0, kc0 * 16), kst1 = KSWZ(kr1, kc1 * 16);
  const int vb0 = (int)(uintptr_t)V_lds + v_rd_base(lane);
  struct { bf16x8 vs0, ks0, ks1; } sr_[2];
#define TROW(j) ((j) < 4 ? ctxrow0 + 64 * (j) : latrow0 + 64 * ((j) - 4))
#define SLOAD(i, j) do { const int rb_ = TROW(j); sr_[i].vs0 = ld8(Vg + (size_t)(rb_ + vr) * 512 + vcol); \
    sr_[i].ks0 = ld8(Kg + (size_t)(rb_ + kr0) * 768 + kcol0); sr_[i].ks1 = ld8(Kg + (size_t)(rb_ + kr1) * 768 + kcol1); } while (0)
#define SWRITE(b, i) do { *(bf16x8*)(V_lds + (b) * SHM_V + vst) = sr_[i].vs0; \
    *(bf16x8*)(K_lds + (b) * SHM_K + kst0) = sr_[i].ks0; *(bf16x8*)(K_lds + (b) * SHM_K + kst1) = sr_[i].ks1; } while (0)
#define SWAIT() asm volatile("s_waitcnt vmcnt(3)" ::: "memory")
#define RESC(a) do { if (__any((a) < 1.f)) { if (hi == 0) al_l[r32] = (a); asm volatile("s_waitcnt lgkmcnt(0)" ::: "memory"); \
    for (int d = 0; d < 2; ++d) for (int r = 0; r < 16; ++r) o[d][r] *= al_l[crow(r, hi)]; } } while (0)
  f32x16 pA0, pA1, pB0, pB1; float mnA, mnB, alA, alB; bf16x8 pa0, pa1, pa2, pa3;
  constexpr int SE = 0, SO = 1;
  SLOAD(SE, 0); asm volatile("s_waitcnt vmcnt(0)" ::: "memory"); SWRITE(0, SE); __syncthreads();
  qkt(pA0, pA1, K_lds, qr, r32, hi); partialSM(pA0, pA1, m_reg, mnA, alA);
  SLOAD(SO, 1); if (2 < NT) SLOAD(SE, 2);
  SWAIT(); SWRITE(1, SO); __syncthreads();
  for (int j = 1; j + 1 < NT; j += 2) {
    SBAR(); qkt(pB0, pB1, K_lds + SHM_K, qr, r32, hi);
    finishSM(pA0, pA1, alA, l_reg, pa0, pa1, pa2, pa3); SBAR();
    SLOAD(SO, j + 2); SBAR();
    pv_d0(o, vb0, pa0, pa1, pa2, pa3); partialSM(pB0, pB1, m_reg, mnB, alB);
    __syncthreads(); SWAIT(); SWRITE(0, SE);
    RESC(alB); __syncthreads();
    SBAR(); qkt(pA0, pA1, K_lds, qr, r32, hi);
    finishSM(pB0, pB1, alB, l_reg, pa0, pa1, pa2, pa3); SBAR();
    if (j + 3 < NT) SLOAD(SE, j + 3); SBAR();
    pv_d0(o, vb0 + SHM_V, pa0, pa1, pa2, pa3); partialSM(pA0, pA1, m_reg, mnA, alA);
    __syncthreads(); SWAIT(); SWRITE(1, SO);
    RESC(alA); __syncthreads();
  }
  SBAR(); qkt(pB0, pB1, K_lds + SHM_K, qr, r32, hi);
  finishSM(pA0, pA1, alA, l_reg, pa0, pa1, pa2, pa3); SBAR();
  pv_d0(o, vb0, pa0, pa1, pa2, pa3); partialSM(pB0, pB1, m_reg, mnB, alB);
  __syncthreads(); RESC(alB);
  finishSM(pB0, pB1, alB, l_reg, pa0, pa1, pa2, pa3); SBAR();
  pv_d0(o, vb0 + SHM_V, pa0, pa1, pa2, pa3);
  if (hi == 0) li_l[r32] = l_reg; asm volatile("s_waitcnt lgkmcnt(0)" ::: "memory");
  float rli[16];
#pragma unroll
  for (int r = 0; r < 16; ++r) rli[r] = __builtin_amdgcn_rcpf(li_l[crow(r, hi)]);
  bf16_t* Ow = Og + (size_t)(qrow0 + wid * QBLK) * ldo + 64 * h;
#pragma unroll
  for (int r = 0; r < 16; ++r) { const int orow = crow(r, hi);
#pragma unroll
    for (int d0 = 0; d0 < 2; ++d0) Ow[(size_t)orow * ldo + d0 * 32 + r32] = f2bf(o[d0][r] * rli[r]); }
#undef TROW
#undef SLOAD
#undef SWRITE
#undef SWAIT
#undef RESC
}
}

DI void phase_attention(const Params& P, int l, char* lds, bf16_t* Og, int ldo) {
    bf16_t* Q = (bf16_t*)(P.ws + WS_Q); const bf16_t* K = (const bf16_t*)(P.ws + WS_K); const bf16_t* V = (const bf16_t*)(P.ws + WS_V);
    for (int u = blockIdx.x; u < 1024; u += gridDim.x) {
        const int bh = (u >> 8) * 8 + (u & 7), qb = (u >> 3) & 31, b = bh >> 3, h = bh & 7;
        __syncthreads();
        att::attn_unit(Q, Og, ldo, K, V, b * SEQ + 256 * qb, h, TL + b * CTX, b * SEQ, 132, lds);
    }
    if (l == 0) {
        for (int u = blockIdx.x; u < 32; u += gridDim.x) {
            const int b = u >> 3, h = u & 7;
            __syncthreads();
            att::attn_unit(Q, Og, ldo, K, V, TL + b * CTX, h, TL + b * CTX, 0, 4, lds);
        }
    }
    __syncthreads();
}

namespace scn {
constexpr int RQ = 0, RK = 16384, RR = 32768;
constexpr int QD = 34816;
constexpr int KN = QD + 64 * 272;
constexpr int KET = KN + 64 * 272;
constexpr int VT = KET + 128 * 144;
constexpr int ST = VT + 128 * 144;
constexpr int PM = ST + 128 * 272;
constexpr int DEC = PM + 64 * 144;
constexpr int END = DEC + 512;
static_assert(END <= LDS_BYTES - 16, "scan LDS");
constexpr size_t US_OFF = 0, DL_OFF = (size_t)64 * 3 * 16384 * 2;
static_assert(DL_OFF + (size_t)64 * 3 * 128 * 4 <= (size_t)3584 * 1024 * 2, "scan hand-off must fit in the dead part of the weight region");
DI int crow(int r, int hi) { return (r & 3) + 8 * (r >> 2) + 4 * hi; }
#define SC_BAR() do { asm volatile("s_waitcnt lgkmcnt(0)" ::: "memory"); __builtin_amdgcn_s_barrier(); asm volatile("" ::: "memory"); } while (0)
#define SMFMA(a, b, c) __builtin_amdgcn_mfma_f32_32x32x16_bf16((a), (b), (c), 0, 0, 0)
}
DI void phase_scan(const Params& P, int l, char* lds, const int pass) {
    using namespace scn;
    const int tid = threadIdx.x, wid = tid >> 6, lane = tid & 63, r32 = lane & 31, hi = lane >> 5;
    const bf16_t* R4 = (const bf16_t*)(P.ws + WS_R4); const bf16_t* SM = (const bf16_t*)(P.ws + WS_SM);
    bf16_t* UST = (bf16_t*)(P.ws + WS_WT + US_OFF); float* DLG = (float*)(P.ws + WS_WT + DL_OFF);
    const int nitems = pass == 1 ? 192 : 256;
    for (int item = blockIdx.x; item < nitems; item += gridDim.x) {
        int seg, scan; if (pass == 1) { seg = item % 3; scan = item / 3; } else { seg = item & 3; scan = item >> 2; }
        const int dir = scan & 1, hd = (scan >> 1) & 7, b = scan >> 4;
        const bool gla = hd < 4; const int hh = hd & 3;
        const int qcol = gla ? hh * 128 : 1536 + hh * 128, kcol = gla ? 512 + hh * 128 : 2048 + hh * 128, vcol = (gla ? 1024 : 2560) + hh * 128;
        bf16_t* Od = (bf16_t*)(P.ws + (dir ? WS_OB : WS_OF)); const int ocol = hd * 128;
        const int pti = wid >> 2, pdj = wid & 3, pd = 32 * pdj + r32;
        const int vt = wid >> 1, dt0 = 2 * (wid & 1);
        bf16x8 w2h = {0, 0, 0, 0, 0, 0, 0, 0}, w2l = {0, 0, 0, 0, 0, 0, 0, 0}; float bias = 0.f, lg = 0.f;
        if (gla) { const float* W2 = P.in[I_GK2] + (size_t)(l * 2 + dir) * 16 * 512 + hh * 128 + pd;
#pragma unroll
            for (int j = 0; j < 8; ++j) { const float w = W2[(8 * hi + j) * 512]; const unsigned u = __float_as_uint(w) & 0xffff0000u; const float res = w - __uint_as_float(u);
                w2h[j] = (short)(u >> 16); w2l[j] = (short)(__float_as_uint(res) >> 16); }
            bias = P.in[I_BGK][(l * 2 + dir) * 512 + hh * 128 + pd]; }
        else lg = -expf(P.in[I_RDEC][(l * 2 + dir) * 4 + hh]);
        f32x16 S0 = {}, S1 = {}; float clsum = 0.f;
        __syncthreads();
        if (pass == 2) {
            for (int sp = 0; sp < seg; ++sp) {
                const bf16_t* U = UST + (size_t)(scan * 3 + sp) * 16384; const float* DL = DLG + (size_t)(scan * 3 + sp) * 128;
                const float e0 = __expf(DL[32 * dt0 + r32]), e1 = __expf(DL[32 * (dt0 + 1) + r32]);
#pragma unroll
                for (int r = 0; r < 16; ++r) { const int v = 32 * vt + crow(r, hi);
                    S0[r] = S0[r] * e0 + bf2f(U[v * 128 + 32 * dt0 + r32]); S1[r] = S1[r] * e1 + bf2f(U[v * 128 + 32 * (dt0 + 1) + r32]); }
            }
#pragma unroll
            for (int r = 0; r < 16; ++r) { const int v = 32 * vt + crow(r, hi);
                *(bf16_t*)(lds + ST + v * 272 + (32 * dt0 + r32) * 2) = f2bf(S0[r]); *(bf16_t*)(lds + ST + v * 272 + (32 * (dt0 + 1) + r32) * 2) = f2bf(S1[r]); }
            { const int i = tid >> 4, j = 32 + (tid & 15) * 2; *(unsigned*)(lds + PM + i * 144 + j * 2) = 0u; }
        }
        u32x4 pq0 = {0u, 0u, 0u, 0u}, pq1 = pq0, pk0, pk1, pr = pq0, pv0, pv1;
#define ROWBASE(n) (dir == 0 ? ((n) < 4 ? TL + b * CTX + 64 * (n) : b * SEQ + 64 * ((n) - 4)) : ((n) < 4 ? TL + b * CTX + 64 * (3 - (n)) : b * SEQ + 64 * (127 - ((n) - 4))))
#define SC_LOADQK(n) do { const int rb_ = ROWBASE(n); \
        if (pass == 2) { pq0 = *(const u32x4*)(R4 + (size_t)(rb_ + (tid >> 4)) * 3072 + qcol + 8 * (tid & 15)); pq1 = *(const u32x4*)(R4 + (size_t)(rb_ + 32 + (tid >> 4)) * 3072 + qcol + 8 * (tid & 15)); } \
        pk0 = *(const u32x4*)(R4 + (size_t)(rb_ + (tid >> 4)) * 3072 + kcol + 8 * (tid & 15)); pk1 = *(const u32x4*)(R4 + (size_t)(rb_ + 32 + (tid >> 4)) * 3072 + kcol + 8 * (tid & 15)); \
        if (tid < 128) pr = *(const u32x4*)(SM + (size_t)(rb_ + (tid >> 1)) * 512 + 416 + dir * 16 + 8 * (tid & 1)); } while (0)
#define SC_LOADV(n) do { const int rb_ = ROWBASE(n); \
        pv0 = *(const u32x4*)(R4 + (size_t)(rb_ + lane) * 3072 + vcol + 8 * wid); pv1 = *(const u32x4*)(R4 + (size_t)(rb_ + lane) * 3072 + vcol + 64 + 8 * wid); } while (0)
#define SC_STOREQK() do { if (pass == 2) { *(u32x4*)(lds + RQ + sr0 * 256 + (tid & 15) * 16) = pq0; *(u32x4*)(lds + RQ + sr1 * 256 + (tid & 15) * 16) = pq1; } \
        *(u32x4*)(lds + RK + sr0 * 256 + (tid & 15) * 16) = pk0; *(u32x4*)(lds + RK + sr1 * 256 + (tid & 15) * 16) = pk1; \
        if (tid < 128) *(u32x4*)(lds + RR + srr * 32 + (tid & 1) * 16) = pr; } while (0)
        const int sr0 = dir ? 63 - (tid >> 4) : (tid >> 4), sr1 = dir ? 31 - (tid >> 4) : 32 + (tid >> 4);
        const int srr = dir ? 63 - (tid >> 1) : (tid >> 1), svi = dir ? 63 - lane : lane;
        const int n0 = 33 * seg;
        SC_LOADQK(n0); SC_STOREQK(); SC_LOADQK(n0 + 1); SC_LOADV(n0);
        for (int n = n0; n < n0 + 33; ++n) {
            int r32v = r32, hiv = hi; asm volatile("" : "+v"(r32v), "+v"(hiv));
            SC_BAR();
            { char* vb = lds + VT + (8 * wid) * 144 + svi * 2;
              const unsigned w0[4] = {pv0.x, pv0.y, pv0.z, pv0.w}, w1[4] = {pv1.x, pv1.y, pv1.z, pv1.w};
#pragma unroll
              for (int e = 0; e < 4; ++e) { *(bf16_t*)(vb + (2 * e) * 144) = (bf16_t)(w0[e] & 0xffffu); *(bf16_t*)(vb + (2 * e + 1) * 144) = (bf16_t)(w0[e] >> 16);
                  *(bf16_t*)(vb + (64 + 2 * e) * 144) = (bf16_t)(w1[e] & 0xffffu); *(bf16_t*)(vb + (64 + 2 * e + 1) * 144) = (bf16_t)(w1[e] >> 16); }
              if (n + 1 < n0 + 33) SC_LOADV(n + 1); }
            {
                f32x16 cum; float cl;
                if (gla) {
                    f32x16 la0, la1;
                    { const bf16x8 a0 = *(const bf16x8*)(lds + RR + r32v * 32 + hiv * 16), a1 = *(const bf16x8*)(lds + RR + (32 + r32v) * 32 + hiv * 16);
                      la0 = SMFMA(a0, w2h, (f32x16{})); la0 = SMFMA(a0, w2l, la0); la1 = SMFMA(a1, w2h, (f32x16{})); la1 = SMFMA(a1, w2l, la1); }
                    float ssum = 0.f;
#pragma unroll
                    for (int r = 0; r < 16; ++r) { const float x0 = la0[r] + bias, x1 = la1[r] + bias;
                        la0[r] = (fminf(x0, 0.f) - __logf(1.f + __expf(-fabsf(x0)))) * (1.f / 16.f);
                        la1[r] = (fminf(x1, 0.f) - __logf(1.f + __expf(-fabsf(x1)))) * (1.f / 16.f);
                        ssum += la0[r] + la1[r]; }
                    cl = ssum + __shfl_xor(ssum, 32);
                    __builtin_amdgcn_sched_barrier(0);
                    cum = f32x16{};
                    bf16x8 tri0, tri1;
#pragma unroll
                    for (int j = 0; j < 8; ++j) { const int k0 = 8 * (j >> 2) + 4 * hiv + (j & 3);
                        tri0[j] = (short)(r32v >= k0 ? 0x3F80 : 0); tri1[j] = (short)(r32v >= k0 + 16 ? 0x3F80 : 0); }
                    const bf16x8 ones = {0x3F80, 0x3F80, 0x3F80, 0x3F80, 0x3F80, 0x3F80, 0x3F80, 0x3F80};
                    const bf16x8 atk0_0 = pti ? ones : tri0, atk0_1 = pti ? ones : tri1;
#pragma unroll
                    for (int st = 0; st < 2; ++st) { bf16x8 h8, l8;
#pragma unroll
                        for (int j = 0; j < 8; ++j) { const float v = la0[8 * st + j]; const unsigned u = __float_as_uint(v) & 0xffff0000u; const float res = v - __uint_as_float(u);
                            h8[j] = (short)(u >> 16); l8[j] = (short)(__float_as_uint(res) >> 16); }
                        const bf16x8 am = st ? atk0_1 : atk0_0; cum = SMFMA(am, h8, cum); cum = SMFMA(am, l8, cum); }
                    if (pti) {
#pragma unroll
                        for (int st = 0; st < 2; ++st) { bf16x8 h8, l8;
#pragma unroll
                            for (int j = 0; j < 8; ++j) { const float v = la1[8 * st + j]; const unsigned u = __float_as_uint(v) & 0xffff0000u; const float res = v - __uint_as_float(u);
                                h8[j] = (short)(u >> 16); l8[j] = (short)(__float_as_uint(res) >> 16); }
                            const bf16x8 am = st ? tri1 : tri0; cum = SMFMA(am, h8, cum); cum = SMFMA(am, l8, cum); } }
                    __builtin_amdgcn_sched_barrier(0);
                } else {
#pragma unroll
                    for (int r = 0; r < 16; ++r) cum[r] = (float)(32 * pti + crow(r, hiv) + 1) * lg;
                    cl = 64.f * lg;
                }
                clsum += cl;
                {
                    const int ibase = 32 * pti + 4 * hiv; const float ecl = __expf(cl);
                    const char* rqb = lds + RQ + ibase * 256 + pd * 2; const char* rkb = lds + RK + ibase * 256 + pd * 2;
                    char* qdb = lds + QD + ibase * 272 + pd * 2; char* knb = lds + KN + ibase * 272 + pd * 2; char* keb = lds + KET + pd * 144 + ibase * 2;
                    if (pass == 2) {
#pragma unroll
                        for (int r = 0; r < 16; ++r) { const int cr = (r & 3) + 8 * (r >> 2);
                            const float c = cum[r]; const float e1 = __expf(c), e2 = __expf(-c);
                            const float q = bf2f(*(const bf16_t*)(rqb + cr * 256)), k = bf2f(*(const bf16_t*)(rkb + cr * 256));
                            const float kn = k * e2;
                            *(bf16_t*)(qdb + cr * 272) = f2bf(q * e1);
                            *(bf16_t*)(knb + cr * 272) = f2bf(kn);
                            *(bf16_t*)(keb + cr * 2) = f2bf(kn * ecl);
                            if ((r & 3) == 3) { asm volatile("" ::: "memory"); } }
                    } else {
#pragma unroll
                        for (int r = 0; r < 16; ++r) { const int cr = (r & 3) + 8 * (r >> 2);
                            const float k = bf2f(*(const bf16_t*)(rkb + cr * 256));
                            *(bf16_t*)(keb + cr * 2) = f2bf(k * __expf(cl - cum[r]));
                            if ((r & 3) == 3) { asm volatile("" ::: "memory"); } }
                    }
                    if (pti == 0 && hiv == 0) *(float*)(lds + DEC + pd * 4) = ecl;
                }
            }
            SC_BAR();
            if (n + 1 < n0 + 33) { SC_STOREQK(); if (n + 2 < n0 + 33) SC_LOADQK(n + 2); }
            f32x16 oacc = {};
            if (pass == 2) {
                if (wid < 3) {
                    const int ti = (wid + 1) >> 1, tj = wid >> 1; f32x16 T0 = {};
#pragma unroll
                    for (int kk = 0; kk < 8; ++kk) { const bf16x8 a = *(const bf16x8*)(lds + QD + (32 * ti + r32v) * 272 + (16 * kk + 8 * hiv) * 2), bb = *(const bf16x8*)(lds + KN + (32 * tj + r32v) * 272 + (16 * kk + 8 * hiv) * 2);
                        T0 = SMFMA(a, bb, T0); }
#pragma unroll
                    for (int r = 0; r < 16; ++r) { const int cr = (r & 3) + 8 * (r >> 2); const int ib = 32 * ti + 4 * hiv, j = 32 * tj + r32v; int jm = j - (dir ? 0 : 1) - ib; asm volatile("" : "+v"(jm));
                        *(bf16_t*)(lds + PM + ib * 144 + j * 2 + cr * 144) = f2bf(cr > jm ? T0[r] : 0.f); }
                }
                { const int ti = wid >> 2, vj = wid & 3;
#pragma unroll
                  for (int kk = 0; kk < 8; ++kk) { const bf16x8 a = *(const bf16x8*)(lds + QD + (32 * ti + r32v) * 272 + (16 * kk + 8 * hiv) * 2), bb = *(const bf16x8*)(lds + ST + (32 * vj + r32v) * 272 + (16 * kk + 8 * hiv) * 2);
                      oacc = SMFMA(a, bb, oacc); } }
            }
            {
                const float dc0 = *(const float*)(lds + DEC + (32 * dt0 + r32v) * 4), dc1 = *(const float*)(lds + DEC + (32 * (dt0 + 1) + r32v) * 4);
#pragma unroll
                for (int r = 0; r < 16; ++r) { S0[r] *= dc0; S1[r] *= dc1; }
#pragma unroll
                for (int kk = 0; kk < 4; ++kk) { const bf16x8 a = *(const bf16x8*)(lds + VT + (32 * vt + r32v) * 144 + (16 * kk + 8 * hiv) * 2);
                    const bf16x8 b0 = *(const bf16x8*)(lds + KET + (32 * dt0 + r32v) * 144 + (16 * kk + 8 * hiv) * 2), b1 = *(const bf16x8*)(lds + KET + (32 * (dt0 + 1) + r32v) * 144 + (16 * kk + 8 * hiv) * 2);
                    S0 = SMFMA(a, b0, S0); S1 = SMFMA(a, b1, S1); }
            }
            if (pass == 2) {
                SC_BAR();
                { const int ti = wid >> 2, vj = wid & 3;
#pragma unroll
                  for (int kk = 0; kk < 4; ++kk) { const bf16x8 a = *(const bf16x8*)(lds + PM + (32 * ti + r32v) * 144 + (16 * kk + 8 * hiv) * 2), bb = *(const bf16x8*)(lds + VT + (32 * vj + r32v) * 144 + (16 * kk + 8 * hiv) * 2);
                      oacc = SMFMA(a, bb, oacc); }
                  const int rb = ROWBASE(n);
#pragma unroll
                  for (int r = 0; r < 16; ++r) { const int i = 32 * ti + crow(r, hiv), row = rb + (dir ? 63 - i : i);
                      Od[(size_t)row * 1024 + ocol + 32 * vj + r32v] = f2bf(oacc[r]); } }
#pragma unroll
                for (int r = 0; r < 16; ++r) { const int cr = (r & 3) + 8 * (r >> 2); char* stb = lds + ST + (32 * vt + 4 * hiv) * 272 + (32 * dt0 + r32v) * 2;
                    *(bf16_t*)(stb + cr * 272) = f2bf(S0[r]); *(bf16_t*)(stb + cr * 272 + 64) = f2bf(S1[r]); }
            }
        }
        if (pass == 1) {
            bf16_t* U = UST + (size_t)(scan * 3 + seg) * 16384;
#pragma unroll
            for (int r = 0; r < 16; ++r) { const int v = 32 * vt + crow(r, hi);
                U[v * 128 + 32 * dt0 + r32] = f2bf(S0[r]); U[v * 128 + 32 * (dt0 + 1) + r32] = f2bf(S1[r]); }
            if (pti == 0 && hi == 0) DLG[(size_t)(scan * 3 + seg) * 128 + pd] = clsum;
        }
#undef ROWBASE
#undef SC_LOADQK
#undef SC_LOADV
#undef SC_STOREQK
    }
    __syncthreads();
}

constexpr int PH_PER_LAYER = 16, N_PHASES = 1 + 2 * PH_PER_LAYER;
#ifndef PHEN
#define PHEN(q) 1
#endif
#ifdef PROBE_GEMM
#define REPG for (int rep_ = 0; rep_ < 2; ++rep_)
#else
#define REPG
#endif
#ifdef PROBE_EW
#define REPE for (int rep_ = 0; rep_ < 2; ++rep_)
#else
#define REPE
#endif
#define PH(k) if (lo <= (k) && (k) < hi && ((k) == lo || (xcd_barrier(xbar), true)))
template <int l>
DI void layer_program(const Params& P, int lo, int hi, LAS unsigned char* lds, unsigned char* lds_raw, const XcdBarrier& xbar) {
    constexpr int base = 1 + PH_PER_LAYER * l;
    constexpr int Mlat = (l == 0) ? TA : TL;
#define WSP(T, off) ((T*)(P.ws + (off)))
#define MODL (WSP(const float, WS_MOD) + (size_t)l * 5 * 6144)
#define HIN_L ((l == 0) ? P.in[I_X] : (const float*)P.out)
#define HIN_C ((l == 0) ? P.in[I_CTX] : WSP(const float, WS_HC))
    PH(base + 0) if (PHEN(0)) REPE { phase_norm(HIN_L, HIN_C, P.in[I_N1W] + l * DM, MODL, 0, 1, WSP(bf16_t, WS_A), TA); if (l > 0) phase_wconv_mixer(P, l, lds); }
    PH(base + 1) if (PHEN(1)) REPG { Epi<EM_PLAIN> E{}; E.O0 = WSP(bf16_t, WS_SM); E.ld0 = 512; run_gemm<EM_PLAIN>(lds, WSP(bf16_t, WS_A), 1024, WSP(bf16_t, WS_WT) + WT_IN, TA, 512, 1024, E); }
    PH(base + 2) if (PHEN(2)) REPG { { Epi<EM_PLAIN> E{}; E.O0 = WSP(bf16_t, WS_Q); E.ld0 = 768; run_gemm<EM_PLAIN>(lds, WSP(bf16_t, WS_SM), 512, WSP(bf16_t, WS_WT) + WT_QB, TA, 768, 256, E); }
                  { Epi<EM_KV> E2{}; E2.O0 = WSP(bf16_t, WS_K); E2.O1 = WSP(bf16_t, WS_V); run_gemm<EM_KV>(lds, WSP(bf16_t, WS_SM) + 256, 512, WSP(bf16_t, WS_WT) + WT_KVB, TA, 1024, 128, E2); } }
    PH(base + 3) if (PHEN(3)) phase_qkpost(P, l);
    PH(base + 4) if (PHEN(4)) {
#ifdef PROBE_ATTN
        phase_attention(P, l, (char*)lds_raw, WSP(bf16_t, WS_OF), 1024);
#endif
        phase_attention(P, l, (char*)lds_raw, WSP(bf16_t, WS_Q), 768); }
    PH(base + 5) if (PHEN(5)) REPG { Epi<EM_BIG> E{}; E.O0 = WSP(bf16_t, WS_R4); E.fa = WSP(const float, WS_ROT); run_gemm<EM_BIG>(lds, WSP(bf16_t, WS_A), 1024, WSP(bf16_t, WS_WT) + WT_IN + (size_t)512 * 1024, TA, 3072, 1024, E); }
    PH(base + 6) if (PHEN(6)) phase_scan(P, l, (char*)lds_raw, 1);
    PH(base + 7) if (PHEN(6)) phase_scan(P, l, (char*)lds_raw, 2);
    PH(base + 8) if (PHEN(7)) phase_scanpost(P, l, Mlat);
    PH(base + 9) if (PHEN(8)) { Epi<EM_GATES> E{}; E.O0 = WSP(bf16_t, WS_R4); E.O1 = WSP(bf16_t, WS_OF); E.fa = P.in[I_BGATE] + (size_t)l * 3072; run_gemm<EM_GATES>(lds, WSP(bf16_t, WS_A), 1024, WSP(bf16_t, WS_WT) + WT_IN + (size_t)3584 * 1024, Mlat, 4096, 1024, E); }
    PH(base + 10) if (PHEN(9)) REPG {
        { Epi<EM_BRANCH> E{}; E.O0 = WSP(bf16_t, WS_OB); E.Gsrc = WSP(bf16_t, WS_R4); E.ipar = 0; run_gemm<EM_BRANCH>(lds, WSP(bf16_t, WS_Q), 768, WSP(bf16_t, WS_WT) + WT_BR, Mlat, 1024, 512, E); }
        { Epi<EM_BRANCH> E{}; E.O0 = WSP(bf16_t, WS_OB); E.Gsrc = WSP(bf16_t, WS_R4) + 1024; E.ipar = 1; run_gemm<EM_BRANCH>(lds, WSP(bf16_t, WS_OF), 1024, WSP(bf16_t, WS_WT) + WT_BR + (size_t)1024 * 512, Mlat, 1024, 512, E); }
        { Epi<EM_BRANCH> E{}; E.O0 = WSP(bf16_t, WS_OB); E.Gsrc = WSP(bf16_t, WS_R4) + 2048; E.ipar = 2; run_gemm<EM_BRANCH>(lds, WSP(bf16_t, WS_OF) + 512, 1024, WSP(bf16_t, WS_WT) + WT_BR + (size_t)2048 * 512, Mlat, 1024, 512, E); } }
    PH(base + 11) if (PHEN(10)) { Epi<EM_RES> E{}; E.fa = MODL; E.ipar = 2; E.hin_l = HIN_L; E.hin_c = HIN_C; E.hout_l = P.out; E.hout_c = WSP(float, WS_HC);
                   run_gemm<EM_RES>(lds, WSP(bf16_t, WS_OB), 1024, WSP(bf16_t, WS_WT) + WT_OUT, Mlat, 1024, 1024, E); }
    PH(base + 12) if (PHEN(11)) REPE { phase_norm(P.out, WSP(const float, WS_HC), P.in[I_N2W] + l * DM, MODL, 3, 4, WSP(bf16_t, WS_A), Mlat); phase_wconv_ffn(P, l, lds); }
    PH(base + 13) if (PHEN(12)) { EpiFfnConv E{}; E.ACT = WSP(bf16_t, WS_G); E.HALO = WSP(float, WS_U); E.wdw = P.in[I_WDW] + (size_t)l * 3 * DFF; E.bdw = P.in[I_BDW] + (size_t)l * DFF; E.X = (LAS float*)(lds + 131072);
                   run_gemm_ffnconv(lds, WSP(bf16_t, WS_A), WSP(bf16_t, WS_WT) + WT_F1, Mlat, E); }
    PH(base + 14) if (PHEN(13)) phase_convfix(P, l);
    PH(base + 15) if (PHEN(14)) { Epi<EM_RES> E{}; E.fa = MODL; E.ipar = 5; E.hin_l = P.out; E.hin_c = WSP(const float, WS_HC); E.hout_l = P.out; E.hout_c = WSP(float, WS_HC);
                   run_gemm<EM_RES>(lds, WSP(bf16_t, WS_G), DFF, WSP(bf16_t, WS_WT) + WT_F2, Mlat, 1024, DFF, E); }
}
__global__ void __launch_bounds__(NTHREADS, 2) fwd_kernel(Params P) {
    extern __shared__ __attribute__((aligned(16))) unsigned char lds_raw[];
    LAS unsigned char* lds = (LAS unsigned char*)lds_raw;
    cg::grid_group grid = cg::this_grid();
    const int lo = P.ph_lo, hi = P.ph_hi;
    Params* G = (Params*)(P.ws + WS_PAR + (size_t)blockIdx.x * 256);
    if (threadIdx.x == 0) {
#pragma unroll
        for (int i = 0; i < 26; ++i) G->in[i] = P.in[i];
        G->out = P.out; G->ws = P.ws; G->ph_lo = lo; G->ph_hi = hi;
    }
    __syncthreads();
    asm volatile("" ::: "memory");
    const Params& Q = *G;
    if (threadIdx.x < 4) ((LAS unsigned*)(lds + LDS_BARW))[threadIdx.x] = 0u;
    __syncthreads();
    const XcdBarrier xbar = xcd_barrier_post((unsigned*)(P.ws + WS_BAR), (volatile LAS unsigned*)(lds + LDS_BARW));
    if (lo < 0) grid.sync();
    PH(0) REPE { phase_prologue(Q, lds); __syncthreads(); phase_wconv_mixer(Q, 0, lds); }
    layer_program<0>(Q, lo, hi, lds, lds_raw, xbar);
    layer_program<1>(Q, lo, hi, lds, lds_raw, xbar);
#ifdef PROBE_SYNC
    for (int i = 0; i < 20; ++i) xcd_barrier(xbar);
#endif
}

#ifndef N_LAUNCH_MODE
#define N_LAUNCH_MODE 1
#endif
extern "C" void kernel_launch(void* const* d_in, const int* in_sizes, int n_in, void* d_out, int out_size, void* d_ws, size_t ws_size, hipStream_t stream) {
    static int grid_blocks = 0;
    if (!grid_blocks) {
        if (n_in != 26 || ws_size < WS_NEED) { fprintf(stderr, "kernel_launch: bad inputs (n_in %d, ws %zu < %zu)\n", n_in, ws_size, (size_t)WS_NEED); return; }
        if (hipFuncSetAttribute((const void*)fwd_kernel, hipFuncAttributeMaxDynamicSharedMemorySize, LDS_BYTES) != hipSuccess) { fprintf(stderr, "kernel_launch: hipFuncSetAttribute failed\n"); return; }
        int dev = 0, cus = 0, per_cu = 0;
        hipGetDevice(&dev);
        hipDeviceGetAttribute(&cus, hipDeviceAttributeMultiprocessorCount, dev);
        hipOccupancyMaxActiveBlocksPerMultiprocessor(&per_cu, fwd_kernel, NTHREADS, LDS_BYTES);
        if (per_cu < 1) { fprintf(stderr, "kernel_launch: occupancy query returned %d\n", per_cu); return; }
        grid_blocks = cus * 1;
    }
    Params p{};
    for (int i = 0; i < 26; ++i) p.in[i] = (const float*)d_in[i];
    p.out = (float*)d_out; p.ws = (unsigned char*)d_ws;
#if N_LAUNCH_MODE == 1
    p.ph_lo = 0; p.ph_hi = N_PHASES;
    if (hipMemsetAsync((unsigned char*)d_ws + WS_BAR, 0, XCD_BAR_WORDS * 4, stream) != hipSuccess) { fprintf(stderr, "kernel_launch: memset of the barrier words failed\n"); return; }
    void* args[] = {&p};
    hipError_t e = hipLaunchCooperativeKernel((const void*)fwd_kernel, dim3(grid_blocks), dim3(NTHREADS), args, LDS_BYTES, stream);
    if (e != hipSuccess) fprintf(stderr, "cooperative launch failed: %s (grid %d)\n", hipGetErrorString(e), grid_blocks);
#else
    for (int ph = 0; ph < N_PHASES; ++ph) {
        p.ph_lo = ph; p.ph_hi = ph + 1;
        hipLaunchKernelGGL(fwd_kernel, dim3(grid_blocks), dim3(NTHREADS), LDS_BYTES, stream, p);
    }
#endif
}
```

Baseline: 6.559 ms.

## Skip online-softmax max tracking using per-head Q/K norm bound; merge attention phases

During Q/K post-processing the kernel computes per-(batch,head) maximum squared norms of the normalized queries and keys and stores them through atomics. It also folds the softmax scale and log2e into Q. Attention then uses the Cauchy-Schwarz bound on logits: if the bound is small, it takes a fixed-max path that skips the running max, rescale and output correction. The context-attention units are folded into the main loop, and the big input-projection GEMM moves into the attention phase, removing one grid barrier. K/V are relocated into the OF/OB buffers. The trade-offs are extra reductions and atomics in qkpost, and a no-max-subtraction exp2 path whose overflow safety depends on that bound.

```diff
diff --git a/kernel.hip b/kernel.hip
--- a/kernel.hip
+++ b/kernel.hip
@@ -173,7 +173,8 @@
 constexpr size_t WS_MOD = 0;
 constexpr size_t WS_PAR = al256(WS_MOD + (size_t)2 * 5 * 6144 * 4);
 constexpr size_t WS_BAR = al256(WS_PAR + (size_t)1024 * 256);
-constexpr size_t WS_ROPE = al256(WS_BAR + (size_t)3456 * 4);
+constexpr size_t WS_QKM = al256(WS_BAR + (size_t)3456 * 4);
+constexpr size_t WS_ROPE = al256(WS_QKM + 256);
 constexpr size_t WS_ROT = al256(WS_ROPE + (size_t)192 * 8 * 8);
 constexpr size_t WS_HC  = al256(WS_ROT + (size_t)8448 * 64 * 8);
 constexpr size_t WS_WT  = al256(WS_HC + (size_t)TC * DM * 4);
@@ -185,16 +186,16 @@
 constexpr size_t WS_SM  = al256(WS_A + (size_t)TA * 1024 * 2);
 constexpr size_t WS_Q   = al256(WS_SM + (size_t)TA * 512 * 2);
 constexpr size_t WS_R4  = al256(WS_Q + (size_t)TA * 768 * 2);
-constexpr size_t WS_K   = WS_R4;
-constexpr size_t WS_V   = al256(WS_K + (size_t)TA * 768 * 2);
 constexpr size_t WS_OF  = al256(WS_R4 + (size_t)TA * 3072 * 2);
 constexpr size_t WS_OB  = al256(WS_OF + (size_t)TA * 1024 * 2);
 constexpr size_t WS_END_MIX = al256(WS_OB + (size_t)TA * 1024 * 2);
+constexpr size_t WS_K   = WS_OF;
+constexpr size_t WS_V   = WS_OB;
 constexpr size_t WS_G   = WS_SM;
 constexpr size_t WS_U   = al256(WS_G + (size_t)TA * DFF * 2);
 constexpr size_t WS_END_FFN = al256(WS_U + (size_t)132 * 6 * DFF * 4);
 constexpr size_t WS_NEED = WS_END_MIX > WS_END_FFN ? WS_END_MIX : WS_END_FFN;
-static_assert(WS_V + (size_t)TA * 512 * 2 <= WS_OF, "K/V overlay must fit in R4");
+static_assert((size_t)TA * 768 * 2 <= (size_t)TA * 1024 * 2, "K/V overlay must fit in OF/OB");
 
 constexpr int LDS_BYTES = 148 * 1024;
 constexpr int LDS_BARW = LDS_BYTES - 16;
@@ -414,7 +415,7 @@
     __syncthreads();
 }
 
-enum { EM_PLAIN = 0, EM_KV, EM_BIG, EM_GATES, EM_BRANCH, EM_RES, EM_FFNIN };
+enum { EM_PLAIN = 0, EM_KV, EM_BIG, EM_GATES, EM_BRANCH, EM_RES, EM_FFNIN, EM_INPROJ };
 template <int MODE> struct Epi {
     static constexpr bool PERM = true, AFTER_DRAIN = false;
     bf16_t* O0; int ld0; bf16_t* O1; int ld1;
@@ -424,6 +425,10 @@
     int ipar;
     DI void emit(int row, int col, f32x4 v0, f32x4 v1) const {
         float f[8] = {v0[0], v0[1], v0[2], v0[3], v1[0], v1[1], v1[2], v1[3]};
+        if (MODE == EM_INPROJ) {
+            if (col < 512) { *(u32x4*)(O1 + (size_t)row * 512 + col) = pack8(f); return; }
+            col -= 512;
+        }
         if (MODE == EM_PLAIN) {
             *(u32x4*)(O0 + (size_t)row * ld0 + col) = pack8(f);
         } else if (MODE == EM_KV) {
@@ -432,7 +437,7 @@
         } else if (MODE == EM_FFNIN) {
             if (col < DFF) *(u32x4*)(O0 + (size_t)row * DFF + col) = pack8(f);
             else           *(u32x4*)(O1 + (size_t)row * DFF + (col - DFF)) = pack8(f);
-        } else if (MODE == EM_BIG) {
+        } else if (MODE == EM_BIG || MODE == EM_INPROJ) {
             const float QS = 0.08838834764831845f;
             if (col < 512) { for (int i = 0; i < 8; ++i) f[i] *= QS; }
             else if (col >= 1536 && col < 2560) {
@@ -572,7 +577,7 @@
     pg8::gemm_phase<EpiFfnConv, pg8::StaticOrder, true, true>((PG8_LAS unsigned char*)lds, g, S, E);
 }
 
-DI void phase_qkpost(const Params& P, int l) {
+DI void phase_qkpost(const Params& P, int l, LAS unsigned* lmax, const bool probe = false) {
     const int tid = threadIdx.x, wave = tid >> 6, lane = tid & 63, gw = blockIdx.x * NWAVES + wave, ngw = gridDim.x * NWAVES;
     const bf16_t* __restrict__ SM = (const bf16_t*)(P.ws + WS_SM); bf16_t* __restrict__ Q = (bf16_t*)(P.ws + WS_Q); bf16_t* __restrict__ K = (bf16_t*)(P.ws + WS_K); bf16_t* __restrict__ V = (bf16_t*)(P.ws + WS_V);
     const f32x2* __restrict__ ROPE = (const f32x2*)(P.ws + WS_ROPE);
@@ -584,6 +589,9 @@
 #pragma unroll
     for (int i = 0; i < 4; ++i) { qnw[8 + i] = qn[64 + 4 * s + i]; knw[8 + i] = kn[64 + 4 * s + i]; }
     const bool second = (s & 2) != 0;
+    constexpr float QC = 0.10206207261596575f * 1.4426950408889634f;
+    if (tid < 64) lmax[tid] = 0u;
+    __syncthreads();
     u32x2 n_cq, n_kr, n_qr; unsigned n_ckv; u32x4 n_qn, n_kn, n_v;
 #define QLOAD(m_) do { const bf16_t* sm_ = SM + (size_t)(m_) * 512; n_cq = *(const u32x2*)(sm_ + 4 * lane); n_ckv = *(const unsigned*)(sm_ + 256 + 2 * lane); n_kr = *(const u32x2*)(sm_ + 384 + 4 * s); \
         n_qn = *(const u32x4*)(Q + (size_t)(m_) * 768 + 64 * h + 8 * s); n_qr = *(const u32x2*)(Q + (size_t)(m_) * 768 + 512 + 32 * h + 4 * s); \
@@ -604,7 +612,7 @@
 #pragma unroll
             for (int e = 0; e < 4; ++e) { cs[e] = 1.f; sn[e] = 0.f; } }
         {
-            bf16_t* qp = Q + (size_t)m * 768;
+            bf16_t* qp = (probe ? (bf16_t*)(P.ws + WS_R4) : Q) + (size_t)m * 768;
             float z[12]; unpack8(qnn, z);
             z[8] = bflo(qrr.x); z[9] = bfhi(qrr.x); z[10] = bflo(qrr.y); z[11] = bfhi(qrr.y);
             float ss = 0.f;
@@ -613,7 +621,12 @@
             ss += __shfl_xor(ss, 1); ss += __shfl_xor(ss, 2); ss += __shfl_xor(ss, 4);
             const float r = rsqrtf(ss * (1.f / 96.f) + EPS);
 #pragma unroll
-            for (int i = 0; i < 12; ++i) z[i] *= r * qnw[i];
+            for (int i = 0; i < 12; ++i) z[i] *= r * qnw[i] * QC;
+            { float n2 = 0.f;
+#pragma unroll
+              for (int i = 0; i < 12; ++i) n2 += z[i] * z[i];
+              n2 += __shfl_xor(n2, 1); n2 += __shfl_xor(n2, 2); n2 += __shfl_xor(n2, 4);
+              if (s == 0 && !probe) atomicMax((unsigned*)&lmax[(b * 8 + h) * 2], __float_as_uint(n2)); }
 #pragma unroll
             for (int e = 0; e < 4; ++e) { const float mine = z[8 + e], other = __shfl_xor(mine, 2);
                 z[8 + e] = second ? (other * sn[e] + mine * cs[e]) : (mine * cs[e] - other * sn[e]); }
@@ -621,7 +634,7 @@
             u32x2 o; o.x = pk2(z[8], z[9]); o.y = pk2(z[10], z[11]); *(u32x2*)(qp + 512 + 32 * h + 4 * s) = o;
         }
         {
-            bf16_t* kp = K + (size_t)m * 768;
+            bf16_t* kp = (probe ? (bf16_t*)(P.ws + WS_R4) + (size_t)TA * 768 : K) + (size_t)m * 768;
             float z[12]; unpack8(knn, z);
 #pragma unroll
             for (int i = 0; i < 8; ++i) z[i] *= s_kv;
@@ -633,6 +646,11 @@
             const float r = rsqrtf(ss * (1.f / 96.f) + EPS);
 #pragma unroll
             for (int i = 0; i < 12; ++i) z[i] *= r * knw[i];
+            { float n2 = 0.f;
+#pragma unroll
+              for (int i = 0; i < 12; ++i) n2 += z[i] * z[i];
+              n2 += __shfl_xor(n2, 1); n2 += __shfl_xor(n2, 2); n2 += __shfl_xor(n2, 4);
+              if (s == 0 && !probe) atomicMax((unsigned*)&lmax[(b * 8 + h) * 2 + 1], __float_as_uint(n2)); }
 #pragma unroll
             for (int e = 0; e < 4; ++e) { const float mine = z[8 + e], other = __shfl_xor(mine, 2);
                 z[8 + e] = second ? (other * sn[e] + mine * cs[e]) : (mine * cs[e] - other * sn[e]); }
@@ -641,13 +659,15 @@
             float vv[8]; unpack8(vraw, vv);
 #pragma unroll
             for (int i = 0; i < 8; ++i) vv[i] *= s_kv;
-            *(u32x4*)(V + (size_t)m * 512 + 8 * lane) = pack8(vv);
+            *(u32x4*)((probe ? (bf16_t*)(P.ws + WS_R4) + (size_t)TA * 1536 : V) + (size_t)m * 512 + 8 * lane) = pack8(vv);
         }
     }
 #undef QLOAD
-}
-
-DI void phase_scanpost(const Params& P, int l, int nrows) {
+    __syncthreads();
+    if (tid < 64 && !probe) atomicMax((unsigned*)(P.ws + WS_QKM) + tid, lmax[tid]);
+}
+
+DI void phase_scanpost(const Params& P, int l, int nrows, const bool probe = false) {
     const int tid = threadIdx.x, wave = tid >> 6, lane = tid & 63, gw = blockIdx.x * NWAVES + wave, ngw = gridDim.x * NWAVES;
     bf16_t* __restrict__ OF = (bf16_t*)(P.ws + WS_OF); const bf16_t* __restrict__ OB = (const bf16_t*)(P.ws + WS_OB);
     const float* gw_ = P.in[I_GON] + l * 128;
@@ -670,7 +690,7 @@
         const float r = rsqrtf(ss * (1.f / 128.f) + EPS);
 #pragma unroll
         for (int i = 0; i < 16; ++i) a[i] *= r * w[i];
-        bf16_t* pf = OF + (size_t)m * 1024 + 16 * lane;
+        bf16_t* pf = (probe ? (bf16_t*)(P.ws + WS_R4) : OF) + (size_t)m * 1024 + 16 * lane;
         *(u32x4*)pf = pack8(a); *(u32x4*)(pf + 8) = pack8(a + 8);
     }
 #undef PLOAD
@@ -718,17 +738,17 @@
 DI unsigned cvtpk(float lo, float hi) { unsigned r; asm volatile("v_cvt_pk_bf16_f32 %0, %1, %2" : "=v"(r) : "v"(lo), "v"(hi)); return r; }
 DI bf16x8 ld8(const bf16_t* p) { return *reinterpret_cast<const bf16x8*>(p); }
 
+constexpr float THR2 = 11.5f;
 DI void partialSM(f32x16& p0, f32x16& p1, float& m_reg, float& mn, float& alpha) {
-  constexpr float C = SCALE * 1.4426950408889634f;
   float pmax = p0[0]; for (int r = 1; r < 16; ++r) pmax = fmaxf(pmax, p0[r]); for (int r = 0; r < 16; ++r) pmax = fmaxf(pmax, p1[r]);
   { auto rr = __builtin_amdgcn_permlane32_swap(__float_as_uint(pmax), __float_as_uint(pmax), false, false);
     pmax = fmaxf(__uint_as_float(rr[0]), __uint_as_float(rr[1])); }
-  if (__builtin_expect(__all(pmax - m_reg <= THR / SCALE), 1)) { mn = m_reg; alpha = 1.f; }
-  else { mn = fmaxf(m_reg, pmax); alpha = __builtin_amdgcn_exp2f((m_reg - mn) * C); m_reg = mn; }
-  float mnC = -mn * C;
-  for (int r = 0; r < 16; ++r) p0[r] = fmaf(p0[r], C, mnC); for (int r = 0; r < 16; ++r) p1[r] = fmaf(p1[r], C, mnC);
+  if (__builtin_expect(__all(pmax - m_reg <= THR2), 1)) { mn = m_reg; alpha = 1.f; }
+  else { mn = fmaxf(m_reg, pmax); alpha = __builtin_amdgcn_exp2f(m_reg - mn); m_reg = mn; }
+  for (int r = 0; r < 16; ++r) p0[r] -= mn; for (int r = 0; r < 16; ++r) p1[r] -= mn;
   for (int r = 0; r < 16; ++r) p0[r] = __builtin_amdgcn_exp2f(p0[r]);
 }
+DI void partialSM_fix(f32x16& p0) { for (int r = 0; r < 16; ++r) p0[r] = __builtin_amdgcn_exp2f(p0[r]); }
 DI void finishSM(f32x16& p0, f32x16& p1, float alpha, float& l_reg, bf16x8& pa0, bf16x8& pa1, bf16x8& pa2, bf16x8& pa3) {
   for (int r = 0; r < 16; ++r) p1[r] = __builtin_amdgcn_exp2f(p1[r]);
   float ps = 0; for (int r = 0; r < 16; ++r) ps += p0[r]; for (int r = 0; r < 16; ++r) ps += p1[r];
@@ -742,14 +762,15 @@
   PK4(p0, 0, pa0); PK4(p0, 8, pa1); PK4(p1, 0, pa2); PK4(p1, 8, pa3);
 #undef PK4
 }
-DI void qkt(f32x16& p0, f32x16& p1, const char* Ks, const bf16x8* qr, int r32, int hi) {
-  p0 = f32x16{}; p1 = f32x16{};
+template <bool FIX>
+DI void qkt(f32x16& p0, f32x16& p1, const char* Ks, const bf16x8* qr, int r32, int hi, const f32x16& init) {
+  const f32x16 zero = {};
 #pragma unroll
   for (int d0 = 0; d0 < 6; ++d0) { int cb = (d0 * 16 + hi * 8) * 2;
     bf16x8 b0 = *reinterpret_cast<const bf16x8*>(Ks + KSWZ(r32, cb));
     bf16x8 b1 = *reinterpret_cast<const bf16x8*>(Ks + KSWZ(32 + r32, cb));
-    p0 = __builtin_amdgcn_mfma_f32_32x32x16_bf16(b0, qr[d0], p0, 0, 0, 0);
-    p1 = __builtin_amdgcn_mfma_f32_32x32x16_bf16(b1, qr[d0], p1, 0, 0, 0); }
+    p0 = __builtin_amdgcn_mfma_f32_32x32x16_bf16(b0, qr[d0], d0 == 0 ? zero : p0, 0, 0, 0);
+    p1 = __builtin_amdgcn_mfma_f32_32x32x16_bf16(b1, qr[d0], d0 == 0 ? zero : p1, 0, 0, 0); }
 }
 DI int v_st(int k, int c) { const int kk = (k & ~0xC) | ((k & 4) << 1) | ((k & 8) >> 1); return ((kk >> 3) * 4 + (c >> 5)) * 512 + ((kk & 7) * 32 + (c & 31)) * 2; }
 DI int v_rd_base(int lane) { return ((lane & 3) << 3) | (((lane >> 2) & 3) << 6) | (((lane >> 4) & 1) << 5) | (((lane >> 5) & 1) << 8); }
@@ -772,11 +793,13 @@
   pv_one<0>(o[0], vb, pa0, pa1, pa2, pa3); pv_one<1>(o[1], vb, pa0, pa1, pa2, pa3);
 }
 
-DI void attn_unit(const bf16_t* Qg, bf16_t* Og, int ldo, const bf16_t* Kg, const bf16_t* Vg, int qrow0, int h, int ctxrow0, int latrow0, int NT, char* lds) {
+template <bool FIX>
+DI void attn_unit(const bf16_t* Qg, bf16_t* Og, int ldo, const bf16_t* Kg, const bf16_t* Vg, int qrow0, int h, int ctxrow0, int latrow0, int NT, char* lds, float bound) {
   const int tid = threadIdx.x, wid = tid >> 6, lane = tid & 63, r32 = lane & 31, hi = lane >> 5;
   char* V_lds = lds; char* K_lds = lds + 2 * SHM_V;
   float* ws = (float*)(lds + 2 * SHM_V + 2 * SHM_K) + wid * 64; float* li_l = ws; float* al_l = ws + 32;
   float m_reg = -1e30f, l_reg = 0; f32x16 o[2] = {}; bf16x8 qr[6];
+  const f32x16 init = {}; (void)bound;
   const bf16_t* Qw = Qg + (size_t)(qrow0 + wid * QBLK + r32) * 768;
 #pragma unroll
   for (int d0 = 0; d0 < 6; ++d0) qr[d0] = ld8(Qw + (d0 < 4 ? 64 * h + 16 * d0 + 8 * hi : 512 + 32 * h + 16 * (d0 - 4) + 8 * hi));
@@ -793,31 +816,32 @@
 #define SWRITE(b, i) do { *(bf16x8*)(V_lds + (b) * SHM_V + vst) = sr_[i].vs0; \
     *(bf16x8*)(K_lds + (b) * SHM_K + kst0) = sr_[i].ks0; *(bf16x8*)(K_lds + (b) * SHM_K + kst1) = sr_[i].ks1; } while (0)
 #define SWAIT() asm volatile("s_waitcnt vmcnt(3)" ::: "memory")
-#define RESC(a) do { if (__any((a) < 1.f)) { if (hi == 0) al_l[r32] = (a); asm volatile("s_waitcnt lgkmcnt(0)" ::: "memory"); \
+#define PSM(p0_, p1_, mn_, al_) do { if (FIX) { partialSM_fix(p0_); al_ = 1.f; } else partialSM(p0_, p1_, m_reg, mn_, al_); } while (0)
+#define RESC(a) do { if (!FIX) if (__any((a) < 1.f)) { if (hi == 0) al_l[r32] = (a); asm volatile("s_waitcnt lgkmcnt(0)" ::: "memory"); \
     for (int d = 0; d < 2; ++d) for (int r = 0; r < 16; ++r) o[d][r] *= al_l[crow(r, hi)]; } } while (0)
   f32x16 pA0, pA1, pB0, pB1; float mnA, mnB, alA, alB; bf16x8 pa0, pa1, pa2, pa3;
   constexpr int SE = 0, SO = 1;
   SLOAD(SE, 0); asm volatile("s_waitcnt vmcnt(0)" ::: "memory"); SWRITE(0, SE); __syncthreads();
-  qkt(pA0, pA1, K_lds, qr, r32, hi); partialSM(pA0, pA1, m_reg, mnA, alA);
+  qkt<FIX>(pA0, pA1, K_lds, qr, r32, hi, init); PSM(pA0, pA1, mnA, alA);
   SLOAD(SO, 1); if (2 < NT) SLOAD(SE, 2);
   SWAIT(); SWRITE(1, SO); __syncthreads();
   for (int j = 1; j + 1 < NT; j += 2) {
-    SBAR(); qkt(pB0, pB1, K_lds + SHM_K, qr, r32, hi);
+    SBAR(); qkt<FIX>(pB0, pB1, K_lds + SHM_K, qr, r32, hi, init);
     finishSM(pA0, pA1, alA, l_reg, pa0, pa1, pa2, pa3); SBAR();
     SLOAD(SO, j + 2); SBAR();
-    pv_d0(o, vb0, pa0, pa1, pa2, pa3); partialSM(pB0, pB1, m_reg, mnB, alB);
+    pv_d0(o, vb0, pa0, pa1, pa2, pa3); PSM(pB0, pB1, mnB, alB);
     __syncthreads(); SWAIT(); SWRITE(0, SE);
     RESC(alB); __syncthreads();
-    SBAR(); qkt(pA0, pA1, K_lds, qr, r32, hi);
+    SBAR(); qkt<FIX>(pA0, pA1, K_lds, qr, r32, hi, init);
     finishSM(pB0, pB1, alB, l_reg, pa0, pa1, pa2, pa3); SBAR();
     if (j + 3 < NT) SLOAD(SE, j + 3); SBAR();
-    pv_d0(o, vb0 + SHM_V, pa0, pa1, pa2, pa3); partialSM(pA0, pA1, m_reg, mnA, alA);
+    pv_d0(o, vb0 + SHM_V, pa0, pa1, pa2, pa3); PSM(pA0, pA1, mnA, alA);
     __syncthreads(); SWAIT(); SWRITE(1, SO);
     RESC(alA); __syncthreads();
   }
-  SBAR(); qkt(pB0, pB1, K_lds + SHM_K, qr, r32, hi);
+  SBAR(); qkt<FIX>(pB0, pB1, K_lds + SHM_K, qr, r32, hi, init);
   finishSM(pA0, pA1, alA, l_reg, pa0, pa1, pa2, pa3); SBAR();
-  pv_d0(o, vb0, pa0, pa1, pa2, pa3); partialSM(pB0, pB1, m_reg, mnB, alB);
+  pv_d0(o, vb0, pa0, pa1, pa2, pa3); PSM(pB0, pB1, mnB, alB);
   __syncthreads(); RESC(alB);
   finishSM(pB0, pB1, alB, l_reg, pa0, pa1, pa2, pa3); SBAR();
   pv_d0(o, vb0 + SHM_V, pa0, pa1, pa2, pa3);
@@ -835,22 +859,21 @@
 #undef SWRITE
 #undef SWAIT
 #undef RESC
+#undef PSM
 }
 }
 
 DI void phase_attention(const Params& P, int l, char* lds, bf16_t* Og, int ldo) {
-    bf16_t* Q = (bf16_t*)(P.ws + WS_Q); const bf16_t* K = (const bf16_t*)(P.ws + WS_K); const bf16_t* V = (const bf16_t*)(P.ws + WS_V);
-    for (int u = blockIdx.x; u < 1024; u += gridDim.x) {
-        const int bh = (u >> 8) * 8 + (u & 7), qb = (u >> 3) & 31, b = bh >> 3, h = bh & 7;
+    const bf16_t* Q = (const bf16_t*)(P.ws + WS_Q); const bf16_t* K = (const bf16_t*)(P.ws + WS_K); const bf16_t* V = (const bf16_t*)(P.ws + WS_V);
+    const unsigned* QKM = (const unsigned*)(P.ws + WS_QKM);
+    for (int u = blockIdx.x; u < 1024 + (l == 0 ? 32 : 0); u += gridDim.x) {
+        int b, h, qrow0, nt;
+        if (u < 1024) { const int bh = (u >> 8) * 8 + (u & 7), qb = (u >> 3) & 31; b = bh >> 3; h = bh & 7; qrow0 = b * SEQ + 256 * qb; nt = 132; }
+        else { b = (u - 1024) >> 3; h = (u - 1024) & 7; qrow0 = TL + b * CTX; nt = 4; }
+        const float bound = sqrtf(__uint_as_float(QKM[(b * 8 + h) * 2]) * __uint_as_float(QKM[(b * 8 + h) * 2 + 1])) * 1.01f + 0.5f;
         __syncthreads();
-        att::attn_unit(Q, Og, ldo, K, V, b * SEQ + 256 * qb, h, TL + b * CTX, b * SEQ, 132, lds);
-    }
-    if (l == 0) {
-        for (int u = blockIdx.x; u < 32; u += gridDim.x) {
-            const int b = u >> 3, h = u & 7;
-            __syncthreads();
-            att::attn_unit(Q, Og, ldo, K, V, TL + b * CTX, h, TL + b * CTX, 0, 4, lds);
-        }
+        if (bound <= 48.f) att::attn_unit<true>(Q, Og, ldo, K, V, qrow0, h, TL + b * CTX, b * SEQ, nt, lds, bound);
+        else att::attn_unit<false>(Q, Og, ldo, K, V, qrow0, h, TL + b * CTX, b * SEQ, nt, lds, 0.f);
     }
     __syncthreads();
 }
@@ -1054,7 +1077,7 @@
     __syncthreads();
 }
 
-constexpr int PH_PER_LAYER = 16, N_PHASES = 1 + 2 * PH_PER_LAYER;
+constexpr int PH_PER_LAYER = 15, N_PHASES = 1 + 2 * PH_PER_LAYER;
 #ifndef PHEN
 #define PHEN(q) 1
 #endif
@@ -1077,32 +1100,41 @@
 #define MODL (WSP(const float, WS_MOD) + (size_t)l * 5 * 6144)
 #define HIN_L ((l == 0) ? P.in[I_X] : (const float*)P.out)
 #define HIN_C ((l == 0) ? P.in[I_CTX] : WSP(const float, WS_HC))
-    PH(base + 0) if (PHEN(0)) REPE { phase_norm(HIN_L, HIN_C, P.in[I_N1W] + l * DM, MODL, 0, 1, WSP(bf16_t, WS_A), TA); if (l > 0) phase_wconv_mixer(P, l, lds); }
+    PH(base + 0) if (PHEN(0)) REPE { if (blockIdx.x == 0 && threadIdx.x < 64) WSP(unsigned, WS_QKM)[threadIdx.x] = 0u;
+        phase_norm(HIN_L, HIN_C, P.in[I_N1W] + l * DM, MODL, 0, 1, WSP(bf16_t, WS_A), TA); if (l > 0) phase_wconv_mixer(P, l, lds); }
     PH(base + 1) if (PHEN(1)) REPG { Epi<EM_PLAIN> E{}; E.O0 = WSP(bf16_t, WS_SM); E.ld0 = 512; run_gemm<EM_PLAIN>(lds, WSP(bf16_t, WS_A), 1024, WSP(bf16_t, WS_WT) + WT_IN, TA, 512, 1024, E); }
     PH(base + 2) if (PHEN(2)) REPG { { Epi<EM_PLAIN> E{}; E.O0 = WSP(bf16_t, WS_Q); E.ld0 = 768; run_gemm<EM_PLAIN>(lds, WSP(bf16_t, WS_SM), 512, WSP(bf16_t, WS_WT) + WT_QB, TA, 768, 256, E); }
                   { Epi<EM_KV> E2{}; E2.O0 = WSP(bf16_t, WS_K); E2.O1 = WSP(bf16_t, WS_V); run_gemm<EM_KV>(lds, WSP(bf16_t, WS_SM) + 256, 512, WSP(bf16_t, WS_WT) + WT_KVB, TA, 1024, 128, E2); } }
-    PH(base + 3) if (PHEN(3)) phase_qkpost(P, l);
+    PH(base + 3) if (PHEN(3)) {
+#ifdef PROBE_EW
+        phase_qkpost(P, l, (LAS unsigned*)lds, true);
+#endif
+        phase_qkpost(P, l, (LAS unsigned*)lds); }
     PH(base + 4) if (PHEN(4)) {
 #ifdef PROBE_ATTN
         phase_attention(P, l, (char*)lds_raw, WSP(bf16_t, WS_OF), 1024);
 #endif
-        phase_attention(P, l, (char*)lds_raw, WSP(bf16_t, WS_Q), 768); }
-    PH(base + 5) if (PHEN(5)) REPG { Epi<EM_BIG> E{}; E.O0 = WSP(bf16_t, WS_R4); E.fa = WSP(const float, WS_ROT); run_gemm<EM_BIG>(lds, WSP(bf16_t, WS_A), 1024, WSP(bf16_t, WS_WT) + WT_IN + (size_t)512 * 1024, TA, 3072, 1024, E); }
-    PH(base + 6) if (PHEN(6)) phase_scan(P, l, (char*)lds_raw, 1);
-    PH(base + 7) if (PHEN(6)) phase_scan(P, l, (char*)lds_raw, 2);
-    PH(base + 8) if (PHEN(7)) phase_scanpost(P, l, Mlat);
-    PH(base + 9) if (PHEN(8)) { Epi<EM_GATES> E{}; E.O0 = WSP(bf16_t, WS_R4); E.O1 = WSP(bf16_t, WS_OF); E.fa = P.in[I_BGATE] + (size_t)l * 3072; run_gemm<EM_GATES>(lds, WSP(bf16_t, WS_A), 1024, WSP(bf16_t, WS_WT) + WT_IN + (size_t)3584 * 1024, Mlat, 4096, 1024, E); }
-    PH(base + 10) if (PHEN(9)) REPG {
+        phase_attention(P, l, (char*)lds_raw, WSP(bf16_t, WS_Q), 768);
+        { Epi<EM_BIG> E{}; E.O0 = WSP(bf16_t, WS_R4); E.fa = WSP(const float, WS_ROT); run_gemm<EM_BIG>(lds, WSP(bf16_t, WS_A), 1024, WSP(bf16_t, WS_WT) + WT_IN + (size_t)512 * 1024, TA, 3072, 1024, E); } }
+    PH(base + 5) if (PHEN(6)) phase_scan(P, l, (char*)lds_raw, 1);
+    PH(base + 6) if (PHEN(6)) phase_scan(P, l, (char*)lds_raw, 2);
+    PH(base + 7) if (PHEN(7)) {
+#ifdef PROBE_EW
+        phase_scanpost(P, l, Mlat, true);
+#endif
+        phase_scanpost(P, l, Mlat); }
+    PH(base + 8) if (PHEN(8)) { Epi<EM_GATES> E{}; E.O0 = WSP(bf16_t, WS_R4); E.O1 = WSP(bf16_t, WS_OF); E.fa = P.in[I_BGATE] + (size_t)l * 3072; run_gemm<EM_GATES>(lds, WSP(bf16_t, WS_A), 1024, WSP(bf16_t, WS_WT) + WT_IN + (size_t)3584 * 1024, Mlat, 4096, 1024, E); }
+    PH(base + 9) if (PHEN(9)) REPG {
         { Epi<EM_BRANCH> E{}; E.O0 = WSP(bf16_t, WS_OB); E.Gsrc = WSP(bf16_t, WS_R4); E.ipar = 0; run_gemm<EM_BRANCH>(lds, WSP(bf16_t, WS_Q), 768, WSP(bf16_t, WS_WT) + WT_BR, Mlat, 1024, 512, E); }
         { Epi<EM_BRANCH> E{}; E.O0 = WSP(bf16_t, WS_OB); E.Gsrc = WSP(bf16_t, WS_R4) + 1024; E.ipar = 1; run_gemm<EM_BRANCH>(lds, WSP(bf16_t, WS_OF), 1024, WSP(bf16_t, WS_WT) + WT_BR + (size_t)1024 * 512, Mlat, 1024, 512, E); }
         { Epi<EM_BRANCH> E{}; E.O0 = WSP(bf16_t, WS_OB); E.Gsrc = WSP(bf16_t, WS_R4) + 2048; E.ipar = 2; run_gemm<EM_BRANCH>(lds, WSP(bf16_t, WS_OF) + 512, 1024, WSP(bf16_t, WS_WT) + WT_BR + (size_t)2048 * 512, Mlat, 1024, 512, E); } }
-    PH(base + 11) if (PHEN(10)) { Epi<EM_RES> E{}; E.fa = MODL; E.ipar = 2; E.hin_l = HIN_L; E.hin_c = HIN_C; E.hout_l = P.out; E.hout_c = WSP(float, WS_HC);
+    PH(base + 10) if (PHEN(10)) { Epi<EM_RES> E{}; E.fa = MODL; E.ipar = 2; E.hin_l = HIN_L; E.hin_c = HIN_C; E.hout_l = P.out; E.hout_c = WSP(float, WS_HC);
                    run_gemm<EM_RES>(lds, WSP(bf16_t, WS_OB), 1024, WSP(bf16_t, WS_WT) + WT_OUT, Mlat, 1024, 1024, E); }
-    PH(base + 12) if (PHEN(11)) REPE { phase_norm(P.out, WSP(const float, WS_HC), P.in[I_N2W] + l * DM, MODL, 3, 4, WSP(bf16_t, WS_A), Mlat); phase_wconv_ffn(P, l, lds); }
-    PH(base + 13) if (PHEN(12)) { EpiFfnConv E{}; E.ACT = WSP(bf16_t, WS_G); E.HALO = WSP(float, WS_U); E.wdw = P.in[I_WDW] + (size_t)l * 3 * DFF; E.bdw = P.in[I_BDW] + (size_t)l * DFF; E.X = (LAS float*)(lds + 131072);
+    PH(base + 11) if (PHEN(11)) REPE { phase_norm(P.out, WSP(const float, WS_HC), P.in[I_N2W] + l * DM, MODL, 3, 4, WSP(bf16_t, WS_A), Mlat); phase_wconv_ffn(P, l, lds); }
+    PH(base + 12) if (PHEN(12)) { EpiFfnConv E{}; E.ACT = WSP(bf16_t, WS_G); E.HALO = WSP(float, WS_U); E.wdw = P.in[I_WDW] + (size_t)l * 3 * DFF; E.bdw = P.in[I_BDW] + (size_t)l * DFF; E.X = (LAS float*)(lds + 131072);
                    run_gemm_ffnconv(lds, WSP(bf16_t, WS_A), WSP(bf16_t, WS_WT) + WT_F1, Mlat, E); }
-    PH(base + 14) if (PHEN(13)) phase_convfix(P, l);
-    PH(base + 15) if (PHEN(14)) { Epi<EM_RES> E{}; E.fa = MODL; E.ipar = 5; E.hin_l = P.out; E.hin_c = WSP(const float, WS_HC); E.hout_l = P.out; E.hout_c = WSP(float, WS_HC);
+    PH(base + 13) if (PHEN(13)) REPE phase_convfix(P, l);
+    PH(base + 14) if (PHEN(14)) { Epi<EM_RES> E{}; E.fa = MODL; E.ipar = 5; E.hin_l = P.out; E.hin_c = WSP(const float, WS_HC); E.hout_l = P.out; E.hout_c = WSP(float, WS_HC);
                    run_gemm<EM_RES>(lds, WSP(bf16_t, WS_G), DFF, WSP(bf16_t, WS_WT) + WT_F2, Mlat, 1024, DFF, E); }
 }
 __global__ void __launch_bounds__(NTHREADS, 2) fwd_kernel(Params P) {
@@ -1123,7 +1155,7 @@
     __syncthreads();
     const XcdBarrier xbar = xcd_barrier_post((unsigned*)(P.ws + WS_BAR), (volatile LAS unsigned*)(lds + LDS_BARW));
     if (lo < 0) grid.sync();
-    PH(0) REPE { phase_prologue(Q, lds); __syncthreads(); phase_wconv_mixer(Q, 0, lds); }
+    PH(0) REPE { phase_prologue(Q, lds); __syncthreads(); phase_wconv_mixer(Q, 0, lds); __syncthreads(); }
     layer_program<0>(Q, lo, hi, lds, lds_raw, xbar);
     layer_program<1>(Q, lo, hi, lds, lds_raw, xbar);
 #ifdef PROBE_SYNC
```

Measured after the change: 6.321 ms. 3.6% less time.
